# Kernel optimization log

Hardware: AMD Instinct MI355X
Metric: run time of the kernel (lower is better)

Reference implementation:

```python
"""Hybrid bidirectional encoder trunk (DEPTH layers) applied to two request batches that share one set of weights.

Each layer has parallel head groups over one mixing width of 1024. A single combined input projection of the
residual stream x has its columns split among three token mixers, and all of them read the same x:
  A  differential attention, 4 heads (two softmax maps per head, learned lambda, per-head RMSNorm)
  B  multi-head latent attention, 6 heads (low-rank q / kv latents, decoupled shared rotary key)
  C  dilated sliding-window attention, 6 heads in 3 (window, dilation) groups (128,1) (512,4) (2048,16);
     keys are gathered by stride and the group outputs are weighted by their softmax denominators.
The head-group outputs are concatenated and passed through one output projection. After that come a DeepNorm
post-LayerNorm, a hierarchical mixture of SwiGLU experts (top-1 group, then top-2 experts inside it) and a
second DeepNorm post-LayerNorm.

Inputs:  x_prompt (BATCH, SEQ, D_MODEL), x_sample (DEC_BATCH, DEC_SEQ, D_MODEL), and the per-layer weights
         stacked on a leading DEPTH axis.
Outputs: (y_prompt (BATCH, SEQ, D_MODEL), y_sample (DEC_BATCH, DEC_SEQ, D_MODEL)).
"""
import math
import jax
import jax.numpy as jnp
from jax import lax
import numpy as np

D_MODEL = 1024
BATCH = 16
SEQ = 2048
DEPTH = 4
DEC_BATCH = 8
DEC_SEQ = 4096

HEAD_DIM = 64
ROPE_THETA = 10000.0
Q_BLOCK = 128
LN_EPS = 1e-5
RMS_EPS = 1e-6
NEG_INF = -1e30

A_HEADS = 4
A_HALF = HEAD_DIM // 2
A_W = A_HEADS * HEAD_DIM

B_HEADS = 6
B_Q_RANK = 256
B_KV_RANK = 128
B_NOPE = 64
B_ROPE = 32
B_V = 64
B_W = B_HEADS * B_V

C_GROUPS = ((128, 1), (512, 4), (2048, 16))
C_HPG = 2
C_HEADS = C_HPG * len(C_GROUPS)
C_W = C_HEADS * HEAD_DIM

COL_A = 3 * A_W
COL_B = B_Q_RANK + B_KV_RANK + B_ROPE
COL_C = 3 * C_W
IN_COLS = COL_A + COL_B + COL_C
MIX_W = A_W + B_W + C_W

N_GROUPS = 4
EXPERTS_PER_GROUP = 8
N_EXPERTS = N_GROUPS * EXPERTS_PER_GROUP
TOP_K_INNER = 2
D_EXPERT = 512
MOE_BLOCK = 128

DN_ALPHA = (2 * DEPTH) ** 0.25
DN_BETA = (8 * DEPTH) ** -0.25


def rope_tables(seq, dim):
    inv_freq = 1.0 / (ROPE_THETA ** (jnp.arange(0, dim, 2, dtype=jnp.float32) / dim))
    ang = jnp.arange(seq, dtype=jnp.float32)[:, None] * inv_freq[None, :]
    return jnp.cos(ang), jnp.sin(ang)


def apply_rope(x, cos, sin):
    shape = (1, x.shape[1]) + (1,) * (x.ndim - 3) + (cos.shape[-1],)
    c = cos.reshape(shape).astype(x.dtype)
    s = sin.reshape(shape).astype(x.dtype)
    x1, x2 = jnp.split(x, 2, axis=-1)
    return jnp.concatenate([x1 * c - x2 * s, x1 * s + x2 * c], axis=-1)


def layer_norm(x, g, b):
    xf = x.astype(jnp.float32)
    mu = jnp.mean(xf, axis=-1, keepdims=True)
    var = jnp.mean(jnp.square(xf - mu), axis=-1, keepdims=True)
    return ((xf - mu) * lax.rsqrt(var + LN_EPS) * g.astype(jnp.float32) + b.astype(jnp.float32)).astype(x.dtype)


def rms_norm(x, g):
    xf = x.astype(jnp.float32)
    ms = jnp.mean(jnp.square(xf), axis=-1, keepdims=True)
    return (xf * lax.rsqrt(ms + RMS_EPS) * g.astype(jnp.float32)).astype(x.dtype)


def to_query_blocks(t):
    b, s = t.shape[:2]
    return jnp.moveaxis(t.reshape((b, s // Q_BLOCK, Q_BLOCK) + t.shape[2:]), 1, 0)


def from_query_blocks(o):
    o = jnp.moveaxis(o, 0, 1)
    return o.reshape((o.shape[0], o.shape[1] * o.shape[2]) + o.shape[3:])


def differential_attention(q, k, v, lam):
    q = q * (A_HALF ** -0.5)

    def block(qb):
        s = jnp.einsum('bqhcd,bkhcd->bchqk', qb, k, preferred_element_type=jnp.float32)
        p = jax.nn.softmax(s, axis=-1)
        w = (p[:, 0] - lam * p[:, 1]).astype(v.dtype)
        return jnp.einsum('bhqk,bkhd->bqhd', w, v)

    return from_query_blocks(lax.map(block, to_query_blocks(q)))


def latent_attention(q_nope, q_rope, k_nope, k_rope, v):
    scale = (B_NOPE + B_ROPE) ** -0.5

    def block(args):
        qn, qr = args
        s = (jnp.einsum('bqhd,bkhd->bhqk', qn, k_nope, preferred_element_type=jnp.float32)
             + jnp.einsum('bqhr,bkr->bhqk', qr, k_rope, preferred_element_type=jnp.float32)) * scale
        p = jax.nn.softmax(s, axis=-1).astype(v.dtype)
        return jnp.einsum('bhqk,bkhd->bqhd', p, v)

    return from_query_blocks(lax.map(block, (to_query_blocks(q_nope), to_query_blocks(q_rope))))


def dilated_window_attention(q, k, v, r, side):
    b, s_len, h, d = q.shape
    L = s_len // r
    nb = -(-L // side)
    lp = nb * side

    def to_sub(t):
        return jnp.swapaxes(t.reshape(b, L, r, h, d), 1, 2).reshape(b * r, L, h, d)

    def from_sub(t):
        rest = t.shape[2:]
        return jnp.swapaxes(t.reshape((b, r, L) + rest), 1, 2).reshape((b, s_len) + rest)

    qs = to_sub(q * (d ** -0.5))
    qs = jnp.pad(qs, ((0, 0), (0, lp - L), (0, 0), (0, 0))).reshape(b * r, nb, side, h, d)
    pad_kv = ((0, 0), (side, lp - L + side), (0, 0), (0, 0))

    def windows(t):
        tb = jnp.pad(to_sub(t), pad_kv).reshape(b * r, nb + 2, side, h, d)
        return jnp.concatenate([tb[:, :-2], tb[:, 1:-1], tb[:, 2:]], axis=2)

    kw, vw = windows(k), windows(v)
    s = jnp.einsum('bnqhd,bnkhd->bnhqk', qs, kw, preferred_element_type=jnp.float32)
    qi = jnp.arange(side)[:, None]
    kt = jnp.arange(3 * side)[None, :]
    rel = kt - side - qi
    kidx = jnp.arange(nb)[:, None, None] * side + kt[None] - side
    valid = (jnp.abs(rel) <= side)[None] & (kidx >= 0) & (kidx < L)
    s = jnp.where(valid[None, :, None], s, NEG_INF)
    lse = jax.nn.logsumexp(s, axis=-1)
    p = jnp.exp(s - lse[..., None]).astype(v.dtype)
    o = jnp.einsum('bnhqk,bnkhd->bnqhd', p, vw).reshape(b * r, lp, h, d)[:, :L]
    lse = jnp.swapaxes(lse, 2, 3).reshape(b * r, lp, h)[:, :L]
    return from_sub(o), from_sub(lse)


def dilated_mixture_attention(q, k, v):
    outs, lses = [], []
    for g, (window, dil) in enumerate(C_GROUPS):
        hs = slice(g * C_HPG, (g + 1) * C_HPG)
        o, l = dilated_window_attention(q[:, :, hs], k[:, :, hs], v[:, :, hs], dil, window // (2 * dil))
        outs.append(o)
        lses.append(l)
    alpha = jax.nn.softmax(jnp.stack(lses), axis=0)
    return jnp.concatenate([o * a[..., None].astype(o.dtype) for o, a in zip(outs, alpha)], axis=2)


def expert_dispatch(xf, eid, ew, w1, w3, w2):
    n, d = xf.shape
    a = n * TOP_K_INNER
    e_flat = eid.reshape(a).astype(jnp.int32)
    order = jnp.argsort(e_flat)
    e_sorted = e_flat[order]
    counts = jnp.bincount(e_flat, length=N_EXPERTS).astype(jnp.int32)
    padded = (counts + MOE_BLOCK - 1) // MOE_BLOCK * MOE_BLOCK
    pad_end = jnp.cumsum(padded)
    pad_start = pad_end - padded
    start = jnp.cumsum(counts) - counts
    dest = pad_start[e_sorted] + jnp.arange(a, dtype=jnp.int32) - start[e_sorted]
    n_blocks = -(-(a + N_EXPERTS * (MOE_BLOCK - 1)) // MOE_BLOCK)
    p_len = n_blocks * MOE_BLOCK
    slot_tok = jnp.full((p_len,), n, jnp.int32).at[dest].set((order // TOP_K_INNER).astype(jnp.int32))
    slot_w = jnp.zeros((p_len,), xf.dtype).at[dest].set(ew.reshape(a)[order].astype(xf.dtype))
    blk_start = jnp.arange(n_blocks, dtype=jnp.int32) * MOE_BLOCK
    blk_exp = jnp.minimum(jnp.searchsorted(pad_end, blk_start, side='right'), N_EXPERTS - 1)
    x_pad = jnp.concatenate([xf, jnp.zeros((1, d), xf.dtype)], axis=0)

    def run(args):
        tok, e = args
        xb = x_pad[tok]
        hid = jax.nn.silu(xb @ w1[e]) * (xb @ w3[e])
        return hid @ w2[e]

    yb = lax.map(run, (slot_tok.reshape(n_blocks, MOE_BLOCK), blk_exp)).reshape(p_len, d)
    y = jnp.zeros((n + 1, d), xf.dtype).at[slot_tok].add(yb * slot_w[:, None])
    return y[:n]


def hierarchical_moe(x, w_coarse, w_fine, w1, w3, w2):
    b, s, d = x.shape
    xf = x.reshape(b * s, d)
    cl = jnp.einsum('nd,dg->ng', xf, w_coarse).astype(jnp.float32)
    cp = jax.nn.softmax(cl, axis=-1)
    grp = jnp.argmax(cl, axis=-1)
    pg = jnp.take_along_axis(cp, grp[:, None], axis=1)[:, 0]
    fl = jnp.einsum('nd,gde->nge', xf, w_fine).astype(jnp.float32)
    fl = jnp.take_along_axis(fl, grp[:, None, None], axis=1)[:, 0]
    tv, ti = lax.top_k(fl, TOP_K_INNER)
    tw = jax.nn.softmax(tv, axis=-1) * pg[:, None]
    eid = grp[:, None] * EXPERTS_PER_GROUP + ti
    return expert_dispatch(xf, eid, tw, w1, w3, w2).reshape(b, s, d)


def encoder_layer(x, layer_idx, rope_a, rope_b, rope_c, w_in, lam_vecs, subln_g, q_norm_g, w_uq,
                  kv_norm_g, w_ukv, w_out, ln1_g, ln1_b, w_coarse, w_fine, w1, w3, w2, ln2_g, ln2_b):
    b, s, _ = x.shape
    h = x @ w_in
    h_a, h_b, h_c = jnp.split(h, [COL_A, COL_A + COL_B], axis=-1)

    qa, ka, va = jnp.split(h_a, 3, axis=-1)
    qa = apply_rope(qa.reshape(b, s, A_HEADS, 2, A_HALF), *rope_a)
    ka = apply_rope(ka.reshape(b, s, A_HEADS, 2, A_HALF), *rope_a)
    va = va.reshape(b, s, A_HEADS, HEAD_DIM)
    lam_init = 0.8 - 0.6 * math.exp(-0.3 * layer_idx)
    lv = lam_vecs.astype(jnp.float32)
    lam = jnp.exp(jnp.sum(lv[0] * lv[1])) - jnp.exp(jnp.sum(lv[2] * lv[3])) + lam_init
    oa = rms_norm(differential_attention(qa, ka, va, lam), subln_g) * (1.0 - lam_init)

    c_q, c_kv, k_rope = jnp.split(h_b, [B_Q_RANK, B_Q_RANK + B_KV_RANK], axis=-1)
    qb = (rms_norm(c_q, q_norm_g) @ w_uq).reshape(b, s, B_HEADS, B_NOPE + B_ROPE)
    q_nope, q_rope = jnp.split(qb, [B_NOPE], axis=-1)
    kvb = (rms_norm(c_kv, kv_norm_g) @ w_ukv).reshape(b, s, B_HEADS, B_NOPE + B_V)
    k_nope, vb = jnp.split(kvb, [B_NOPE], axis=-1)
    ob = latent_attention(q_nope, apply_rope(q_rope, *rope_b), k_nope, apply_rope(k_rope, *rope_b), vb)

    qc, kc, vc = [t.reshape(b, s, C_HEADS, HEAD_DIM) for t in jnp.split(h_c, 3, axis=-1)]
    oc = dilated_mixture_attention(apply_rope(qc, *rope_c), apply_rope(kc, *rope_c), vc)

    mix = jnp.concatenate([oa.reshape(b, s, A_W), ob.reshape(b, s, B_W), oc.reshape(b, s, C_W)], axis=-1) @ w_out
    x = layer_norm(DN_ALPHA * x + mix, ln1_g, ln1_b)
    x = layer_norm(DN_ALPHA * x + hierarchical_moe(x, w_coarse, w_fine, w1, w3, w2), ln2_g, ln2_b)
    return x


def setup_inputs(seed: int = 0) -> dict:
    key = jax.random.key(seed)
    ks = jax.random.split(key, 20)
    f32 = jnp.float32

    def nrm(k, shape, scale):
        return jax.random.normal(k, shape, f32) * scale

    in_scale = np.concatenate([
        np.ones(2 * A_W), np.full(A_W, DN_BETA),
        np.ones(COL_B),
        np.ones(2 * C_W), np.full(C_W, DN_BETA)]).astype(np.float32)
    ukv_scale = np.tile(np.concatenate([np.ones(B_NOPE), np.full(B_V, DN_BETA)]), B_HEADS).astype(np.float32)
    return {
        'x_prompt': nrm(ks[0], (BATCH, SEQ, D_MODEL), 1.0),
        'x_sample': nrm(ks[1], (DEC_BATCH, DEC_SEQ, D_MODEL), 1.0),
        'w_in': nrm(ks[2], (DEPTH, D_MODEL, IN_COLS), D_MODEL ** -0.5) * in_scale,
        'diff_lambda': nrm(ks[3], (DEPTH, 4, A_HALF), 0.1),
        'diff_subln': 1.0 + nrm(ks[4], (DEPTH, HEAD_DIM), 0.1),
        'mla_q_norm': 1.0 + nrm(ks[5], (DEPTH, B_Q_RANK), 0.1),
        'mla_w_uq': nrm(ks[6], (DEPTH, B_Q_RANK, B_HEADS * (B_NOPE + B_ROPE)), B_Q_RANK ** -0.5),
        'mla_kv_norm': 1.0 + nrm(ks[7], (DEPTH, B_KV_RANK), 0.1),
        'mla_w_ukv': nrm(ks[8], (DEPTH, B_KV_RANK, B_HEADS * (B_NOPE + B_V)), B_KV_RANK ** -0.5) * ukv_scale,
        'w_out': nrm(ks[9], (DEPTH, MIX_W, D_MODEL), MIX_W ** -0.5 * DN_BETA),
        'ln1_g': 1.0 + nrm(ks[10], (DEPTH, D_MODEL), 0.1),
        'ln1_b': nrm(ks[11], (DEPTH, D_MODEL), 0.02),
        'moe_w_coarse': nrm(ks[12], (DEPTH, D_MODEL, N_GROUPS), D_MODEL ** -0.5),
        'moe_w_fine': nrm(ks[13], (DEPTH, N_GROUPS, D_MODEL, EXPERTS_PER_GROUP), D_MODEL ** -0.5),
        'moe_w1': nrm(ks[14], (DEPTH, N_EXPERTS, D_MODEL, D_EXPERT), D_MODEL ** -0.5),
        'moe_w3': nrm(ks[15], (DEPTH, N_EXPERTS, D_MODEL, D_EXPERT), D_MODEL ** -0.5 * DN_BETA),
        'moe_w2': nrm(ks[16], (DEPTH, N_EXPERTS, D_EXPERT, D_MODEL), D_EXPERT ** -0.5 * DN_BETA),
        'ln2_g': 1.0 + nrm(ks[17], (DEPTH, D_MODEL), 0.1),
        'ln2_b': nrm(ks[18], (DEPTH, D_MODEL), 0.02),
    }


def reference(x_prompt, x_sample, w_in, diff_lambda, diff_subln, mla_q_norm, mla_w_uq, mla_kv_norm,
              mla_w_ukv, w_out, ln1_g, ln1_b, moe_w_coarse, moe_w_fine, moe_w1, moe_w3, moe_w2, ln2_g, ln2_b):
    def trunk(x):
        s = x.shape[1]
        rope_a = rope_tables(s, A_HALF)
        rope_b = rope_tables(s, B_ROPE)
        rope_c = rope_tables(s, HEAD_DIM)
        for l in range(DEPTH):
            x = encoder_layer(x, l, rope_a, rope_b, rope_c, w_in[l], diff_lambda[l], diff_subln[l],
                              mla_q_norm[l], mla_w_uq[l], mla_kv_norm[l], mla_w_ukv[l], w_out[l],
                              ln1_g[l], ln1_b[l], moe_w_coarse[l], moe_w_fine[l], moe_w1[l], moe_w3[l],
                              moe_w2[l], ln2_g[l], ln2_b[l])
        return x

    y_prompt = trunk(x_prompt)
    y_sample = trunk(x_sample)
    return (y_prompt, y_sample)
```

## Files before the change

kernel.hip:

```cpp
#include <hip/hip_runtime.h>
#include <cstdio>
#include <cstdint>

#ifndef OPT_ATTN
#define OPT_ATTN 1
#endif
#ifndef OPT_GEMM
#define OPT_GEMM 1
#endif
#ifndef MK_ONE_LAUNCH
#define MK_ONE_LAUNCH 1
#endif

#define GAS __attribute__((address_space(1)))
#define LAS __attribute__((address_space(3)))
typedef unsigned short bf16_t;
typedef short bf16x8 __attribute__((ext_vector_type(8)));
typedef float f32x4 __attribute__((ext_vector_type(4)));
typedef float f32x2 __attribute__((ext_vector_type(2)));
typedef float f32x16 __attribute__((ext_vector_type(16)));
typedef unsigned u32x4 __attribute__((ext_vector_type(4)));
typedef unsigned u32x2 __attribute__((ext_vector_type(2)));
typedef GAS unsigned gu32;
#define RLX_AGENT __ATOMIC_RELAXED, __HIP_MEMORY_SCOPE_AGENT
#define LDS_WAIT() asm volatile("s_waitcnt lgkmcnt(0)" ::: "memory")
#define VM_WAIT() asm volatile("s_waitcnt vmcnt(0)" ::: "memory")
#define MFMA32(a, b, c) __builtin_amdgcn_mfma_f32_32x32x16_bf16(a, b, c, 0, 0, 0)

__device__ __forceinline__ unsigned f2bf(float f) { unsigned u = __builtin_bit_cast(unsigned, f); return (u + 0x7fffu + ((u >> 16) & 1u)) >> 16; }
__device__ __forceinline__ unsigned pk2(float lo, float hi) { typedef float f2_ __attribute__((ext_vector_type(2))); typedef __bf16 b2_ __attribute__((ext_vector_type(2))); f2_ v = {lo, hi}; b2_ b = __builtin_convertvector(v, b2_); return __builtin_bit_cast(unsigned, b); }
__device__ __forceinline__ float bf2f(unsigned short b) { return __builtin_bit_cast(float, (unsigned)b << 16); }
__device__ __forceinline__ int crow(int r, int hi) { return (r & 3) + 8 * (r >> 2) + 4 * hi; }
template <int K> __device__ __forceinline__ float shx(float v) { static_assert(K < 32, "xor 32: use xsum32 / xmax32 / xpair32"); return __uint_as_float((unsigned)__builtin_amdgcn_ds_swizzle((int)__float_as_uint(v), (K << 10) | 0x1f)); }
__device__ __forceinline__ float xsum32(float v) { auto rr = __builtin_amdgcn_permlane32_swap(__float_as_uint(v), __float_as_uint(v), false, false); return __uint_as_float(rr[0]) + __uint_as_float(rr[1]); }
__device__ __forceinline__ float xmax32(float v) { auto rr = __builtin_amdgcn_permlane32_swap(__float_as_uint(v), __float_as_uint(v), false, false); return fmaxf(__uint_as_float(rr[0]), __uint_as_float(rr[1])); }
__device__ __forceinline__ float xpair32(float lo, float hi) { auto rr = __builtin_amdgcn_permlane32_swap(__float_as_uint(lo), __float_as_uint(hi), false, false); return __uint_as_float(rr[0]) + __uint_as_float(rr[1]); }
__device__ __forceinline__ float wave_sum(float v) {
    v += shx<1>(v); v += shx<2>(v); v += shx<4>(v); v += shx<8>(v); v += shx<16>(v);
    return xsum32(v);
}
__device__ __forceinline__ float fast_exp2(float x) { return __builtin_amdgcn_exp2f(x); }

constexpr int NTOK = 65536, DM = 1024, DEPTH = 4;
constexpr int NTOK_P = 32768;
constexpr int HP = 2560;
constexpr int HC_AQ = 0, HC_AK = 256, HC_AV = 512, HC_CQ_LAT = 768, HC_CKV = 1024, HC_KROPE = 1152, HC_CQ = 1280, HC_CK = 1664, HC_CV = 2048;
constexpr int QBP = 768, KVP = 768;
constexpr int MIX_A = 0, MIX_B = 256, MIX_C = 640;
constexpr int NEXP = 32, DEXP = 512;
constexpr float LOG2E = 1.4426950408889634f;
constexpr float SC_A = 0.17677669529663687f * LOG2E;
constexpr float SC_B = 0.10206207261596575f * LOG2E;
constexpr float SC_C = 0.125f * LOG2E;
constexpr float DN_ALPHA = 1.681792830507429f;
constexpr float LN_EPS = 1e-5f, RMS_EPS = 1e-6f;

constexpr size_t MiB = 1u << 20;
constexpr size_t WS_CTL = 0, CTL_ZERO_BYTES = 64 * 1024;
constexpr size_t WS_ROPE32 = 4 * MiB;
constexpr size_t WS_ROPE64 = 5 * MiB;
constexpr size_t WS_WIN = 8 * MiB;
constexpr size_t WS_WOUT = 28 * MiB;
constexpr size_t WS_WUQ = 36 * MiB;
constexpr size_t WS_WUKV = 38 * MiB;
constexpr size_t WS_W13 = 40 * MiB;
constexpr size_t WS_W2 = 104 * MiB;
constexpr size_t WS_XB = 136 * MiB;
constexpr size_t WS_H = 264 * MiB;
constexpr size_t WS_QB = 584 * MiB;
constexpr size_t WS_KVB = 680 * MiB;
constexpr size_t WS_MIX = 776 * MiB;
constexpr size_t WS_RSTD = 904 * MiB;
constexpr size_t WS_LSEC = 905 * MiB;
constexpr size_t WS_TW = 907 * MiB;
constexpr size_t WS_LIST = 908 * MiB;
constexpr size_t WS_LW = 924 * MiB;
constexpr size_t WS_END = 940 * MiB;
constexpr size_t WS_HID = WS_H;
constexpr size_t WS_YB = WS_H + 136 * MiB;
static_assert(WS_YB + 256 * MiB <= WS_KVB + 96 * MiB, "YB overlay");
constexpr int LIST_CAP = 131072;
constexpr int CW_TMO = 0;
constexpr int CW_CNT = 64;
constexpr int CW_BAR = 4096;

constexpr int RING_BYTES = 131072;
constexpr int MISC_OFF = RING_BYTES + 320;
constexpr int LDS_BYTES = 147456;
constexpr int NWAVES = 8, NTHREADS = 512;

#define XB_TMO      128
#define XB_XCNT(j)  (256  + 64 * (j))
#define XB_XSUB(j)  (1280 + 64 * (j))
#define XB_XGEN(j)  (2304 + 64 * (j))
#define XB_TOP      3328
#define XB_TOPGEN   3392
#define XCD_BAR_WORDS 3456
#define XB_SPIN_CAP (1u << 22)
__device__ __forceinline__ unsigned xb_ld(unsigned* p)              { return __hip_atomic_load(p, __ATOMIC_RELAXED, __HIP_MEMORY_SCOPE_AGENT); }
__device__ __forceinline__ unsigned xb_add(unsigned* p, unsigned v) { return __hip_atomic_fetch_add(p, v, __ATOMIC_RELAXED, __HIP_MEMORY_SCOPE_AGENT); }
__device__ __forceinline__ unsigned xb_xcc_id() { return (unsigned)__builtin_amdgcn_s_getreg((3 << 11) | 20) & 0xFu; }
#define XB_SPIN(cond, bar) do { unsigned _sp = 0; while (cond) { __builtin_amdgcn_s_sleep(1); \
    if ((++_sp & 255u) == 0u) { if (xb_ld(&(bar)[XB_TMO])) break; if (_sp > XB_SPIN_CAP) { atomicAdd(&(bar)[XB_TMO], 1u); break; } } } } while (0)
struct XcdBarrier { unsigned* bar; unsigned x; volatile LAS unsigned* st; };
__device__ __forceinline__ XcdBarrier xcd_barrier_post(unsigned* bar, volatile LAS unsigned* st) {
    XcdBarrier b; b.bar = bar; b.x = xb_xcc_id(); b.st = st;
    if (threadIdx.x == 0) (void)xb_add(&bar[XB_XCNT(b.x)], 1u);
    return b;
}
__device__ __forceinline__ void xcd_barrier_complete(unsigned* bar, unsigned x, unsigned& nloc, unsigned& nx) {
    const unsigned G = gridDim.x * gridDim.y * gridDim.z;
    unsigned sum, cnt, mine, sp = 0u;
    for (;;) {
        sum = 0u; cnt = 0u; mine = 0u;
#pragma unroll
        for (unsigned j = 0; j < 16; ++j) { const unsigned c = xb_ld(&bar[XB_XCNT(j)]); sum += c; cnt += (c > 0u) ? 1u : 0u; mine = (j == x) ? c : mine; }
        if (sum == G) break;
        __builtin_amdgcn_s_sleep(1);
        if ((++sp & 255u) == 0u) { if (xb_ld(&bar[XB_TMO])) break; if (sp > XB_SPIN_CAP) { atomicAdd(&bar[XB_TMO], 1u); break; } }
    }
    nloc = mine > 0u ? mine : 1u; nx = cnt > 0u ? cnt : 1u;
}
__device__ __forceinline__ void xcd_barrier(const XcdBarrier& b) {
    asm volatile("s_waitcnt vmcnt(0)" ::: "memory");
    __syncthreads();
    if (threadIdx.x == 0) {
        unsigned* bar = b.bar;
        __builtin_amdgcn_s_waitcnt(0);
        unsigned nloc = b.st[0], nx = b.st[1];
        if (nloc == 0u) { xcd_barrier_complete(bar, b.x, nloc, nx); b.st[0] = nloc; b.st[1] = nx; }
        const unsigned old = xb_add(&bar[XB_XSUB(b.x)], 1u);
        const unsigned gen = old / nloc;
        if (old + 1u == (gen + 1u) * nloc) {
            __builtin_amdgcn_fence(__ATOMIC_RELEASE, "agent");
            asm volatile("s_waitcnt vmcnt(0)" ::: "memory");
            const unsigned og = xb_add(&bar[XB_TOP], 1u);
            const unsigned tg = og / nx;
            if (og + 1u == (tg + 1u) * nx) xb_add(&bar[XB_TOPGEN], 1u);
            else XB_SPIN(xb_ld(&bar[XB_TOPGEN]) == tg, bar);
            __builtin_amdgcn_fence(__ATOMIC_ACQUIRE, "agent");
            xb_add(&bar[XB_XGEN(b.x)], 1u);
            asm volatile("s_waitcnt vmcnt(0)" ::: "memory");
        } else {
            XB_SPIN(xb_ld(&bar[XB_XGEN(b.x)]) == gen, bar);
            __builtin_amdgcn_fence(__ATOMIC_ACQUIRE, "agent");
            asm volatile("s_waitcnt vmcnt(0)" ::: "memory");
        }
    }
    __syncthreads();
}

struct Args {
    const float* x_prompt; const float* x_sample; const float* w_in; const float* diff_lambda; const float* diff_subln; const float* mla_q_norm; const float* mla_w_uq;
    const float* mla_kv_norm; const float* mla_w_ukv; const float* w_out; const float* ln1_g; const float* ln1_b; const float* moe_w_coarse; const float* moe_w_fine;
    const float* moe_w1; const float* moe_w3; const float* moe_w2; const float* ln2_g; const float* ln2_b;
    float* out; unsigned char* ws; int ph_lo, ph_hi, use_bar, pad;
};
struct Frame {
    LAS unsigned char* lds; unsigned char* ldsg;
    int tid, lane, wave, G, gw, NGW, bid;
    gu32* ctl; unsigned char* ws;
};
__device__ __forceinline__ void launder(Frame& F) {
    int wv = F.wave; asm volatile("" : "+s"(wv)); F.wave = wv;
    int t; asm volatile("v_mbcnt_lo_u32_b32 %0, -1, 0\n\tv_mbcnt_hi_u32_b32 %0, -1, %0" : "=v"(t)); F.lane = t; F.tid = wv * 64 + t;
    int b = (int)blockIdx.x; asm volatile("" : "+s"(b)); F.bid = b; F.gw = b * NWAVES + F.wave;
    unsigned char* w = F.ws; asm volatile("" : "+s"(w)); F.ws = w; F.ctl = (gu32*)(w + WS_CTL);
}
struct SeqInfo { int base, len, pos; };
__device__ __forceinline__ SeqInfo seqinfo(int m) { SeqInfo s; if (m < NTOK_P) { s.base = m & ~2047; s.len = 2048; } else { s.base = m & ~4095; s.len = 4096; } s.pos = m - s.base; return s; }

template <class ColMap>
__device__ __forceinline__ void transpose_item(const float* W, int N, bf16_t* WT, int ldd, LAS float* scr, int k0, int n0, const ColMap& cm, const float* kscale, int lane) {
    const int sc = cm(n0 + (lane & 31));
#pragma unroll 8
    for (int i = 0; i < 32; ++i) { const int kk = 2 * i + (lane >> 5); float v = 0.f; if (sc >= 0) { v = W[(size_t)(k0 + kk) * N + sc]; if (kscale) v *= kscale[k0 + kk]; } scr[kk * 33 + (lane & 31)] = v; }
    LDS_WAIT(); asm volatile("" ::: "memory");
    const int c = lane & 7;
#pragma unroll
    for (int j = 0; j < 4; ++j) { const int n = (lane >> 3) + 8 * j; const LAS float* s = scr + (8 * c) * 33 + n;
        u32x4 o; o.x = pk2(s[0 * 33], s[1 * 33]); o.y = pk2(s[2 * 33], s[3 * 33]); o.z = pk2(s[4 * 33], s[5 * 33]); o.w = pk2(s[6 * 33], s[7 * 33]);
        *(u32x4*)(WT + (size_t)(n0 + n) * ldd + k0 + 8 * c) = o; }
    LDS_WAIT(); asm volatile("" ::: "memory");
}
__device__ __forceinline__ void transpose_item_v4(const float* Wsrc, int N, bf16_t* WTdst, int ldd, LAS float* scr, int lane) {
    const int c4 = (lane & 7) * 4, kr = lane >> 3;
    f32x4 t[8];
#pragma unroll
    for (int i = 0; i < 8; ++i) t[i] = *(const f32x4*)(Wsrc + (size_t)(i * 8 + kr) * N + c4);
#pragma unroll
    for (int i = 0; i < 8; ++i) { const int kk = i * 8 + kr; scr[(c4 + 0) * 65 + kk] = t[i].x; scr[(c4 + 1) * 65 + kk] = t[i].y; scr[(c4 + 2) * 65 + kk] = t[i].z; scr[(c4 + 3) * 65 + kk] = t[i].w; }
    LDS_WAIT(); asm volatile("" ::: "memory");
    const int c = lane & 7;
#pragma unroll
    for (int j = 0; j < 4; ++j) { const int n = (lane >> 3) + 8 * j; const LAS float* p = scr + n * 65 + 8 * c;
        u32x4 o; o.x = pk2(p[0], p[1]); o.y = pk2(p[2], p[3]); o.z = pk2(p[4], p[5]); o.w = pk2(p[6], p[7]);
        *(u32x4*)(WTdst + (size_t)n * ldd + 8 * c) = o; }
    LDS_WAIT(); asm volatile("" ::: "memory");
}
struct WinMap {
    __device__ __forceinline__ int operator()(int n) const {
        if (n < 512) { const int t = n & 31; return (n & ~31) + (t >> 1) + 16 * (t & 1); }
        if (n < 1152) return n;
        if (n < 1184) { const int t = n - 1152; return 1152 + (t >> 1) + 16 * (t & 1); }
        if (n < 1280) return -1;
        if (n < 2048) { const int u = n - 1280, t = u & 63; return 1184 + (u & ~63) + (t >> 1) + 32 * (t & 1); }
        if (n < 2432) return 1952 + (n - 2048);
        return -1;
    }
};
struct UqMap { __device__ __forceinline__ int operator()(int n) const { if (n >= 576) return -1; const int h = n / 96, t = n - 96 * h; if (t < 64) return n; const int u = t - 64; return 96 * h + 64 + (u >> 1) + 16 * (u & 1); } };
struct IdMap { __device__ __forceinline__ int operator()(int n) const { return n; } };
struct W13Map { __device__ __forceinline__ int operator()(int n) const { return (n >> 8) * 128 + (n & 127); } };

__device__ __forceinline__ void p0_prologue(Frame& F, const Args& a) {
    LAS float* scr = (LAS float*)(F.lds + F.wave * 16384);
    { float2* r32 = (float2*)(F.ws + WS_ROPE32); float2* r64 = (float2*)(F.ws + WS_ROPE64);
      for (int i = F.gw * 64 + F.lane; i < 4096 * 16; i += F.NGW * 64) { const int pos = i >> 4, j = i & 15; const float inv = 1.0f / powf(10000.0f, (float)(2 * j) / 32.0f); const float ang = (float)pos * inv; r32[i] = make_float2(cosf(ang), sinf(ang)); }
      for (int i = F.gw * 64 + F.lane; i < 4096 * 32; i += F.NGW * 64) { const int pos = i >> 5, j = i & 31; const float inv = 1.0f / powf(10000.0f, (float)(2 * j) / 64.0f); const float ang = (float)pos * inv; r64[i] = make_float2(cosf(ang), sinf(ang)); } }
    constexpr int I_WIN = (1024 / 64) * (2560 / 32), I_WOUT = (1024 / 64) * (1024 / 32), I_UQ = (256 / 64) * (768 / 32), I_UKV = (256 / 64) * (768 / 32);
    constexpr int PER_L = I_WIN + I_WOUT + I_UQ + I_UKV;
    for (int it = F.gw; it < DEPTH * PER_L; it += F.NGW) {
        const int l = it / PER_L; int r = it - l * PER_L;
        if (r < I_WIN) { const int kb = r / 80, nb = r % 80; transpose_item(a.w_in + (size_t)l * 1024 * 2336, 2336, (bf16_t*)(F.ws + WS_WIN) + (size_t)l * 2560 * 1024, 1024, scr, kb * 64, nb * 32, WinMap(), nullptr, F.lane); continue; } r -= I_WIN;
        if (r < I_WOUT) { const int kb = r / 32, nb = r % 32; transpose_item(a.w_out + (size_t)l * 1024 * 1024, 1024, (bf16_t*)(F.ws + WS_WOUT) + (size_t)l * 1024 * 1024, 1024, scr, kb * 64, nb * 32, IdMap(), nullptr, F.lane); continue; } r -= I_WOUT;
        if (r < I_UQ) { const int kb = r / 24, nb = r % 24; transpose_item(a.mla_w_uq + (size_t)l * 256 * 576, 576, (bf16_t*)(F.ws + WS_WUQ) + (size_t)l * 768 * 256, 256, scr, kb * 64, nb * 32, UqMap(), a.mla_q_norm + l * 256, F.lane); continue; } r -= I_UQ;
        { const int kb = r / 24, nb = r % 24; bf16_t* dst = (bf16_t*)(F.ws + WS_WUKV) + (size_t)l * 768 * 256;
          if (kb < 2) transpose_item(a.mla_w_ukv + (size_t)l * 128 * 768, 768, dst, 256, scr, kb * 64, nb * 32, IdMap(), a.mla_kv_norm + l * 128, F.lane);
          else { const int c = F.lane & 7;
#pragma unroll
              for (int j = 0; j < 4; ++j) { const int n = (F.lane >> 3) + 8 * j; *(u32x4*)(dst + (size_t)(nb * 32 + n) * 256 + kb * 64 + 8 * c) = (u32x4){0u, 0u, 0u, 0u}; } } }
    }
    bf16_t* XB = (bf16_t*)(F.ws + WS_XB);
    for (int m = F.gw; m < NTOK; m += F.NGW) {
        const float* src = (m < NTOK_P) ? a.x_prompt + (size_t)m * DM : a.x_sample + (size_t)(m - NTOK_P) * DM;
#pragma unroll
        for (int j = 0; j < 4; ++j) { const f32x4 v = *((const f32x4*)src + F.lane + 64 * j);
            u32x2 w; w.x = pk2(v.x, v.y); w.y = pk2(v.z, v.w); *((u32x2*)(XB + (size_t)m * DM) + F.lane + 64 * j) = w; }
    }
}

template <class Epi, class RowMap>
__device__ __forceinline__ void sg_tile(const bf16_t* A, int lda, const bf16_t* B0, const bf16_t* B1, int ldb, int K, int m0, int c0, const Epi& E, const RowMap& RM, int lane) {
    const int r32 = lane & 31, hi = lane >> 5;
    const bf16_t* ap = A + (size_t)RM.src(m0 + r32) * lda + 8 * hi;
    const bf16_t* b0p = B0 + (size_t)r32 * ldb + 8 * hi;
    const bf16_t* b1p = B1 + (size_t)r32 * ldb + 8 * hi;
    f32x16 acc0 = {}, acc1 = {};
#pragma unroll 4
    for (int k = 0; k < K; k += 16) {
        const bf16x8 af = *(const bf16x8*)(ap + k), bf0 = *(const bf16x8*)(b0p + k), bf1 = *(const bf16x8*)(b1p + k);
        acc0 = MFMA32(bf0, af, acc0); acc1 = MFMA32(bf1, af, acc1);
    }
#pragma unroll
    for (int g = 0; g < 4; ++g) { const f32x4 v0 = {acc0[4 * g], acc0[4 * g + 1], acc0[4 * g + 2], acc0[4 * g + 3]}, v1 = {acc1[4 * g], acc1[4 * g + 1], acc1[4 * g + 2], acc1[4 * g + 3]};
        E.put(m0 + r32, c0, 8 * g + 4 * hi, v0, v1); }
}
struct IdRows { __device__ __forceinline__ int src(int m) const { return m; } };

__device__ __forceinline__ void store_bf8(bf16_t* p, f32x4 a, f32x4 b) { u32x4 w; w.x = pk2(a.x, a.y); w.y = pk2(a.z, a.w); w.z = pk2(b.x, b.y); w.w = pk2(b.z, b.w); *(u32x4*)p = w; }
__device__ __forceinline__ void store_bf4(bf16_t* p, f32x4 v) { u32x2 w; w.x = pk2(v.x, v.y); w.y = pk2(v.z, v.w); *(u32x2*)p = w; }
struct EpiH {
    static constexpr bool INPLACE = false;
    static constexpr bool PERM = true;
    bf16_t* H; const float2* rope32; const float2* rope64;
    __device__ __forceinline__ f32x4 xf(int pos, int col, f32x4 v) const {
        if (col < 512 || (col >= HC_KROPE && col < HC_KROPE + 32)) {
            const int j0 = (col & 31) >> 1; const f32x4 cs = *(const f32x4*)(rope32 + pos * 16 + j0);
            f32x4 o; o.x = v.x * cs.x - v.y * cs.y; o.y = v.x * cs.y + v.y * cs.x; o.z = v.z * cs.z - v.w * cs.w; o.w = v.z * cs.w + v.w * cs.z;
            if (col < 256) o = o * SC_A; v = o;
        } else if (col >= HC_CQ && col < HC_CV) {
            const int j0 = ((col - HC_CQ) & 63) >> 1; const f32x4 cs = *(const f32x4*)(rope64 + pos * 32 + j0);
            f32x4 o; o.x = v.x * cs.x - v.y * cs.y; o.y = v.x * cs.y + v.y * cs.x; o.z = v.z * cs.z - v.w * cs.w; o.w = v.z * cs.w + v.w * cs.z;
            if (col < HC_CK) o = o * SC_C; v = o;
        }
        return v;
    }
    __device__ __forceinline__ void put4(int row, int col, f32x4 v) const { store_bf4(H + (size_t)row * HP + col, xf(seqinfo(row).pos, col, v)); }
    __device__ __forceinline__ void put(int row, int c0, int cc, f32x4 v0, f32x4 v1) const { put4(row, c0 + cc, v0); put4(row, c0 + 32 + cc, v1); }
    template <class U> __device__ __forceinline__ void put8(const U&, int row, int col, f32x4 v0, f32x4 v1) const { const int pos = seqinfo(row).pos; store_bf8(H + (size_t)row * HP + col, xf(pos, col, v0), xf(pos, col + 4, v1)); }
    struct Pre { f32x4 c0, c1; };
    __device__ __forceinline__ static f32x4 rot(f32x4 v, f32x4 cs) { f32x4 o; o.x = v.x * cs.x - v.y * cs.y; o.y = v.x * cs.y + v.y * cs.x; o.z = v.z * cs.z - v.w * cs.w; o.w = v.z * cs.w + v.w * cs.z; return o; }
    template <class U> __device__ __forceinline__ Pre pre(const U&, int row, int col) const { Pre p; p.c0 = (f32x4){0.f, 0.f, 0.f, 0.f}; p.c1 = p.c0; const int pos = seqinfo(row).pos;
        if (col < 512 || (col >= HC_KROPE && col < HC_KROPE + 32)) { const f32x4* t = (const f32x4*)(rope32 + pos * 16 + ((col & 31) >> 1)); p.c0 = t[0]; p.c1 = t[1]; }
        else if (col >= HC_CQ && col < HC_CV) { const f32x4* t = (const f32x4*)(rope64 + pos * 32 + (((col - HC_CQ) & 63) >> 1)); p.c0 = t[0]; p.c1 = t[1]; }
        return p; }
    template <class U> __device__ __forceinline__ void fin8(const U&, int row, int col, f32x4 v0, f32x4 v1, const Pre& p) const {
        if (col < 512 || (col >= HC_KROPE && col < HC_KROPE + 32)) { v0 = rot(v0, p.c0); v1 = rot(v1, p.c1); if (col < 256) { v0 = v0 * SC_A; v1 = v1 * SC_A; } }
        else if (col >= HC_CQ && col < HC_CV) { v0 = rot(v0, p.c0); v1 = rot(v1, p.c1); if (col < HC_CK) { v0 = v0 * SC_C; v1 = v1 * SC_C; } }
        store_bf8(H + (size_t)row * HP + col, v0, v1); }
};
struct EpiUQ {
    static constexpr bool INPLACE = false;
    static constexpr bool PERM = true;
    bf16_t* Q; const float* rstd; const float2* rope32;
    __device__ __forceinline__ f32x4 xf(int row, int col, f32x4 v, float rs) const {
        v = v * rs;
        const int t = col % 96;
        if (t >= 64) { const int pos = seqinfo(row).pos; const int j0 = (t - 64) >> 1; const f32x4 cs = *(const f32x4*)(rope32 + pos * 16 + j0);
            f32x4 o; o.x = v.x * cs.x - v.y * cs.y; o.y = v.x * cs.y + v.y * cs.x; o.z = v.z * cs.z - v.w * cs.w; o.w = v.z * cs.w + v.w * cs.z; v = o; }
        return v * SC_B;
    }
    __device__ __forceinline__ void put4(int row, int col, f32x4 v) const { if (col >= 576) return; store_bf4(Q + (size_t)row * QBP + col, xf(row, col, v, rstd[2 * row])); }
    template <class U> __device__ __forceinline__ void put8(const U&, int row, int col, f32x4 v0, f32x4 v1) const { if (col >= 576) return; const float rs = rstd[2 * row]; store_bf8(Q + (size_t)row * QBP + col, xf(row, col, v0, rs), xf(row, col + 4, v1, rs)); }
    __device__ __forceinline__ void put(int row, int c0, int cc, f32x4 v0, f32x4 v1) const { put4(row, c0 + cc, v0); put4(row, c0 + 32 + cc, v1); }
    struct Pre { float rs; f32x4 c0, c1; };
    template <class U> __device__ __forceinline__ Pre pre(const U&, int row, int col) const { Pre p; p.rs = rstd[2 * row]; p.c0 = (f32x4){0.f, 0.f, 0.f, 0.f}; p.c1 = p.c0;
        if (col < 576 && (col % 96) >= 64) { const f32x4* t = (const f32x4*)(rope32 + seqinfo(row).pos * 16 + (((col % 96) - 64) >> 1)); p.c0 = t[0]; p.c1 = t[1]; }
        return p; }
    template <class U> __device__ __forceinline__ void fin8(const U&, int row, int col, f32x4 v0, f32x4 v1, const Pre& p) const { if (col >= 576) return;
        v0 = v0 * p.rs; v1 = v1 * p.rs; if ((col % 96) >= 64) { v0 = EpiH::rot(v0, p.c0); v1 = EpiH::rot(v1, p.c1); }
        store_bf8(Q + (size_t)row * QBP + col, v0 * SC_B, v1 * SC_B); }
};
struct EpiUKV {
    static constexpr bool INPLACE = false;
    static constexpr bool PERM = true;
    bf16_t* KV; const float* rstd;
    template <class U> __device__ __forceinline__ void put8(const U&, int row, int col, f32x4 v0, f32x4 v1) const { const float rs = rstd[2 * row + 1]; store_bf8(KV + (size_t)row * KVP + col, v0 * rs, v1 * rs); }
    __device__ __forceinline__ void put4(int row, int col, f32x4 v) const { store_bf4(KV + (size_t)row * KVP + col, v * rstd[2 * row + 1]); }
    __device__ __forceinline__ void put(int row, int c0, int cc, f32x4 v0, f32x4 v1) const { put4(row, c0 + cc, v0); put4(row, c0 + 32 + cc, v1); }
    struct Pre { float rs; };
    template <class U> __device__ __forceinline__ Pre pre(const U&, int row, int) const { Pre p; p.rs = rstd[2 * row + 1]; return p; }
    template <class U> __device__ __forceinline__ void fin8(const U&, int row, int col, f32x4 v0, f32x4 v1, const Pre& p) const { store_bf8(KV + (size_t)row * KVP + col, v0 * p.rs, v1 * p.rs); }
};
struct EpiRes {
    static constexpr bool INPLACE = true;
    static constexpr bool PERM = false;
    float* X; const float* xp; const float* xs; float* D;
    template <class U> __device__ __forceinline__ void put4(const U&, int row, int col, f32x4 v) const { put4(row, col, v); }
    __device__ __forceinline__ void put4(int row, int col, f32x4 v) const {
        const f32x4* p = (const f32x4*)(X + (size_t)row * DM + col);
        const f32x4 r = xp ? *(const f32x4*)(((row < NTOK_P) ? xp + (size_t)row * DM : xs + (size_t)(row - NTOK_P) * DM) + col) : *p;
        *(f32x4*)(D + (size_t)row * DM + col) = r * DN_ALPHA + v; }
    __device__ __forceinline__ void put(int row, int c0, int cc, f32x4 v0, f32x4 v1) const { put4(row, c0 + cc, v0); put4(row, c0 + 32 + cc, v1); }
    struct Pre { f32x4 a, b; };
    template <class U> __device__ __forceinline__ Pre pre(const U&, int row, int col) const { Pre p;
        const float* src = xp ? ((row < NTOK_P) ? xp + (size_t)row * DM : xs + (size_t)(row - NTOK_P) * DM) : X + (size_t)row * DM;
        p.a = *(const f32x4*)(src + col); p.b = *(const f32x4*)(src + col + 16); return p; }
    template <class U> __device__ __forceinline__ void fin4x2(const U&, int row, int col, f32x4 v0, f32x4 v1, const Pre& p) const {
        *(f32x4*)(D + (size_t)row * DM + col) = p.a * DN_ALPHA + v0; *(f32x4*)(D + (size_t)row * DM + col + 16) = p.b * DN_ALPHA + v1; }
};
__device__ __forceinline__ float silu_f(float x) { return x / (1.0f + __expf(-x)); }
struct EpiHid {
    static constexpr bool INPLACE = false;
    static constexpr bool PERM = true;
    bf16_t* HID;
    __device__ __forceinline__ f32x4 act(f32x4 g, f32x4 u) const { f32x4 o; o.x = silu_f(g.x) * u.x; o.y = silu_f(g.y) * u.y; o.z = silu_f(g.z) * u.z; o.w = silu_f(g.w) * u.w; return o; }
    template <class U> __device__ __forceinline__ void putp8(const U&, int row, int col, f32x4 g0, f32x4 g1, f32x4 u0, f32x4 u1) const { store_bf8(HID + (size_t)row * DEXP + col, act(g0, u0), act(g1, u1)); }
    __device__ __forceinline__ void putp(int row, int col, f32x4 g, f32x4 u) const { f32x4 o; o.x = silu_f(g.x) * u.x; o.y = silu_f(g.y) * u.y; o.z = silu_f(g.z) * u.z; o.w = silu_f(g.w) * u.w; store_bf4(HID + (size_t)row * DEXP + col, o); }
    __device__ __forceinline__ void put(int row, int c0, int cc, f32x4 v0, f32x4 v1) const { putp(row, c0 + cc, v0, v1); }
};
struct EpiY {
    static constexpr bool INPLACE = false;
    bf16_t* YB; const float* tw; const int* list; int seg0, cnt;
    __device__ __forceinline__ void put4(int row, int col, f32x4 v) const { const int r = row - seg0; if (r >= cnt) return; const int a = list[r]; store_bf4(YB + (size_t)a * DM + col, v * tw[a]); }
    __device__ __forceinline__ void put(int row, int c0, int cc, f32x4 v0, f32x4 v1) const { put4(row, c0 + cc, v0); put4(row, c0 + 32 + cc, v1); }
};

struct EpiYO {
    static constexpr bool INPLACE = false;
    static constexpr bool PERM = true;
    bf16_t* YB; const float* tw; const int* list; const LAS int* seg; const float* lw;
    template <class U> __device__ __forceinline__ void put8(const U& u, int row, int col, f32x4 v0, f32x4 v1) const {
        const int r = row - __builtin_amdgcn_readfirstlane(seg[u.e]); if (r >= __builtin_amdgcn_readfirstlane(seg[33 + u.e])) return; const int a = list[(size_t)u.e * LIST_CAP + r]; const float w = tw[a]; store_bf8(YB + (size_t)a * DM + col, v0 * w, v1 * w); }
    struct Pre { int a; float w; };
    template <class U> __device__ __forceinline__ Pre pre(const U& u, int row, int) const { Pre p; p.a = -1; p.w = 0.f;
        const int r = row - __builtin_amdgcn_readfirstlane(seg[u.e]); if (r < __builtin_amdgcn_readfirstlane(seg[33 + u.e])) { p.a = list[(size_t)u.e * LIST_CAP + r]; p.w = lw[(size_t)u.e * LIST_CAP + r]; } return p; }
    template <class U> __device__ __forceinline__ void fin8(const U&, int, int col, f32x4 v0, f32x4 v1, const Pre& p) const { if (p.a >= 0) store_bf8(YB + (size_t)p.a * DM + col, v0 * p.w, v1 * p.w); }
};
template <class Epi>
__device__ __forceinline__ void sg_phase(Frame& F, const bf16_t* A, int lda, const bf16_t* Bt, int ldb, int M, int N, int K, const Epi& E) {
    const int nN = N / 64, items = (M / 32) * nN;
    for (int it = F.gw; it < items; it += F.NGW) { const int mt = it / nN, nt = it - mt * nN;
        sg_tile(A, lda, Bt + (size_t)(nt * 64) * ldb, Bt + (size_t)(nt * 64 + 32) * ldb, ldb, K, mt * 32, nt * 64, E, IdRows(), F.lane); }
}


namespace pg8 {
constexpr int BM = 256, BK = 64, HALF = 128, HTB = HALF * BK * 2, NXCD = 8, WGM = 8;
__host__ __device__ __forceinline__ int lds_byte(int r, int c) { const int st = (r >> 4) * 2 + (c >> 5), rr = r & 15, cc = c & 31, ob = rr * 64 + cc * 2; return st * 1024 + (ob ^ (((ob >> 9) & 1) << 5)); }
__host__ __device__ __forceinline__ void stage_rc(int b, int& R, int& C) { const int st = b / 1024, sb = b % 1024, swz = sb ^ (((sb >> 9) & 1) << 5); R = (st >> 1) * 16 + swz / 64; C = (st & 1) * 32 + (swz % 64) / 2; }
__host__ __device__ __forceinline__ int perm32(int rho) { const int n = rho >> 4, i = rho & 15; return 8 * (i >> 2) + 4 * n + (i & 3); }
struct Unit { int pm, pn, e; const char* a; const char* b; };
__device__ __forceinline__ bool order_next(int i, int G, int c, int nM, int nN, int& pm, int& pn) {
    const int nwg = nM * nN; const long L = (long)i * G + c; if (L >= nwg) return false;
    int wgid = (int)L; { const int q = nwg / NXCD, r = nwg % NXCD, xcd = wgid % NXCD, off = wgid / NXCD; wgid = (xcd < r ? xcd * (q + 1) : r * (q + 1) + (xcd - r) * q) + off; }
    const int nig = WGM * nN, gid = wgid / nig, fm = gid * WGM, gsz = (nM - fm) < WGM ? (nM - fm) : WGM;
    pm = fm + ((wgid % nig) % gsz); pn = (wgid % nig) / gsz; return true;
}
struct DenseSched {
    const char* A; const char* Bt; int nM, nN, G, c; size_t tstepA, tstepB;
    __device__ __forceinline__ void init(const bf16_t* A_, int lda, const bf16_t* Bt_, int M, int N, int K, int G_, int c_) { A = (const char*)A_; Bt = (const char*)Bt_; nM = M / BM; nN = N / BM; G = G_; c = c_; tstepA = (size_t)BM * lda * 2; tstepB = (size_t)BM * K * 2; }
    __device__ __forceinline__ bool next(int i, Unit& u) const { if (!order_next(i, G, c, nM, nN, u.pm, u.pn)) return false; u.e = 0; u.a = A + (size_t)u.pm * tstepA; u.b = Bt + (size_t)u.pn * tstepB; return true; }
    __device__ __forceinline__ unsigned arow(const Unit&, int) const { return 0u; }
};
struct PanelSched {
    const char* A; const char* Bt; int pm, nN; size_t tstepB;
    __device__ __forceinline__ void init(const bf16_t* A_, int lda, const bf16_t* Bt_, int pm_, int N, int K) { pm = pm_; nN = N / BM; A = (const char*)A_ + (size_t)pm_ * BM * lda * 2; Bt = (const char*)Bt_; tstepB = (size_t)BM * K * 2; }
    __device__ __forceinline__ bool next(int i, Unit& u) const { if (i >= nN) return false; u.pm = pm; int pn = i + (pm % nN); if (pn >= nN) pn -= nN; u.pn = pn; u.e = 0; u.a = A; u.b = Bt + (size_t)pn * tstepB; return true; }
    __device__ __forceinline__ unsigned arow(const Unit&, int) const { return 0u; }
};
template <class Epi, bool PAIR> struct EpiApply;
template <class Epi, class Sched, bool GATHER, bool PAIR>
__device__ __forceinline__ void gemm_phase(LAS unsigned char* lds, int tid, int K, int lda, const Sched& S, const Epi& E) {
    const int wid = __builtin_amdgcn_readfirstlane(tid >> 6), lane = tid & 63, wr = wid >> 2, wc = wid & 3, fr = lane & 15, fq = lane >> 4;
    const int nt = K / BK;
    unsigned voffA[2], voffB[2]; int RA[2], CA[2];
#pragma unroll
    for (int i = 0; i < 2; ++i) { int R, C; stage_rc(tid * 16 + i * 8192, R, C); const int Rb = Epi::PERM ? ((R & ~31) + perm32(R & 31)) : R; RA[i] = R; CA[i] = C;
        voffA[i] = (unsigned)(R * lda + C) * 2u; voffB[i] = (unsigned)(Rb * K + C) * 2u; }
    const size_t kstep = (size_t)(BK * 2);
    const size_t hstepA = (size_t)HALF * lda * 2, hstepB = (size_t)HALF * K * 2;
    const unsigned ldsw = (unsigned)wid * 1024u;
    const int aoff = lds_byte(wr * 64 + fr, fq * 8), boff = lds_byte(wc * 32 + fr, fq * 8);
#define PG8_SA(b, h) (((b) * 2 + (h)) * HTB)
#define PG8_SB(b, h) ((4 + (b) * 2 + (h)) * HTB)
#define PG8_STAGE(bufoff, gbase, voff) do { _Pragma("unroll") for (int _i = 0; _i < 2; ++_i) \
        __builtin_amdgcn_global_load_lds((const unsigned*)((const char*)(gbase) + (voff)[_i]), (LAS unsigned*)(lds + (bufoff) + ldsw + _i * 8192), 16, 0, 0); } while (0)
#define PG8_STAGE_A(bufoff, ab, vg, h, koff) do { if (GATHER) { PG8_STAGE(bufoff, (ab) + (koff), (vg)[h]); } else { PG8_STAGE(bufoff, (ab) + (h) * hstepA + (koff), voffA); } } while (0)
#define PG8_LDA(dst, b, h) do { _Pragma("unroll") for (int m = 0; m < 4; ++m) _Pragma("unroll") for (int k = 0; k < 2; ++k) dst[m][k] = *(const LAS bf16x8*)(lds + PG8_SA(b, h) + aoff + m * 2048 + k * 1024); } while (0)
#define PG8_LDB(dst, b, h) do { _Pragma("unroll") for (int n = 0; n < 2; ++n) _Pragma("unroll") for (int k = 0; k < 2; ++k) dst[n][k] = *(const LAS bf16x8*)(lds + PG8_SB(b, h) + boff + n * 2048 + k * 1024); } while (0)
#define PG8_MMA(ai, bj, At, Bt) do { __builtin_amdgcn_s_setprio(1); _Pragma("unroll") for (int m = 0; m < 4; ++m) _Pragma("unroll") for (int n = 0; n < 2; ++n) _Pragma("unroll") for (int k = 0; k < 2; ++k) \
        acc[ai][bj][m][n] = __builtin_amdgcn_mfma_f32_16x16x32_bf16(Bt[n][k], At[m][k], acc[ai][bj][m][n], 0, 0, 0); __builtin_amdgcn_s_setprio(0); } while (0)
#define PG8_WAIT_V(n) asm volatile("s_waitcnt vmcnt(" #n ")" ::: "memory")
#define PG8_WAIT_L(n) asm volatile("s_waitcnt lgkmcnt(" #n ")" ::: "memory")
#define PG8_BAR __builtin_amdgcn_s_barrier()
#define PG8_SCHED __builtin_amdgcn_sched_barrier(0)
    Unit cur, nxt; int ui = 0;
    if (!S.next(0, cur)) return;
    f32x4 acc[2][2][4][2];
#pragma unroll
    for (int a = 0; a < 2; ++a)
#pragma unroll
        for (int b = 0; b < 2; ++b)
#pragma unroll
            for (int m = 0; m < 4; ++m)
#pragma unroll
                for (int n = 0; n < 2; ++n) acc[a][b][m][n] = (f32x4){0.f, 0.f, 0.f, 0.f};
    bf16x8 At[4][2], B0[2][2], B1[2][2];
    unsigned vgc[2][2] = {{0u, 0u}, {0u, 0u}}, vgn[2][2] = {{0u, 0u}, {0u, 0u}};
    if (GATHER) {
#pragma unroll
        for (int h = 0; h < 2; ++h)
#pragma unroll
            for (int i = 0; i < 2; ++i) vgc[h][i] = S.arow(cur, h * HALF + RA[i]) * (unsigned)(lda * 2) + (unsigned)CA[i] * 2u;
    }
    const char* cA = cur.a; const char* cB = cur.b;
    PG8_STAGE(PG8_SB(0, 0), cB, voffB); PG8_STAGE(PG8_SB(0, 1), cB + hstepB, voffB); PG8_STAGE_A(PG8_SA(0, 0), cA, vgc, 0, 0); PG8_STAGE_A(PG8_SA(0, 1), cA, vgc, 1, 0);
    if (wr == 1) PG8_BAR;
    PG8_WAIT_V(2); PG8_BAR;
    PG8_STAGE(PG8_SB(1, 0), cB + kstep, voffB); PG8_STAGE_A(PG8_SA(1, 0), cA, vgc, 0, kstep); PG8_STAGE(PG8_SB(1, 1), cB + hstepB + kstep, voffB);
    PG8_WAIT_V(6); PG8_BAR;
    for (;;) {
        const bool has_next = S.next(ui + 1, nxt);
        const char* nA = has_next ? nxt.a : cA; const char* nB = has_next ? nxt.b : cB;
        if (GATHER) {
#pragma unroll
            for (int h = 0; h < 2; ++h)
#pragma unroll
                for (int i = 0; i < 2; ++i) vgn[h][i] = has_next ? (S.arow(nxt, h * HALF + RA[i]) * (unsigned)(lda * 2) + (unsigned)CA[i] * 2u) : vgc[h][i];
        }
#pragma clang loop unroll(disable)
        for (int t = 0; t < nt; t += 2) {
            const bool last = (t == nt - 2);
            const size_t k1 = (size_t)(t + 1) * kstep;
            const char* a2 = last ? nA : cA; const char* b2 = last ? nB : cB + (size_t)(t + 2) * kstep; const size_t ka2 = last ? 0 : (size_t)(t + 2) * kstep;
            const char* b3 = b2 + kstep; const size_t ka3 = ka2 + kstep;
            unsigned v2[2][2];
#pragma unroll
            for (int h = 0; h < 2; ++h)
#pragma unroll
                for (int i = 0; i < 2; ++i) v2[h][i] = last ? vgn[h][i] : vgc[h][i];
            PG8_LDB(B0, 0, 0); PG8_LDB(B1, 0, 1); PG8_SCHED; PG8_LDA(At, 0, 0); PG8_STAGE_A(PG8_SA(1, 1), cA, vgc, 1, k1);
            PG8_WAIT_V(8); PG8_WAIT_L(0); PG8_BAR; PG8_MMA(0, 0, At, B0); PG8_MMA(0, 1, At, B1); PG8_BAR; PG8_SCHED;
            PG8_LDA(At, 0, 1); PG8_STAGE(PG8_SB(0, 0), b2, voffB); PG8_STAGE(PG8_SB(0, 1), b2 + hstepB, voffB); PG8_STAGE_A(PG8_SA(0, 0), a2, v2, 0, ka2);
            PG8_WAIT_V(8); PG8_WAIT_L(0); PG8_BAR; PG8_MMA(1, 0, At, B0); PG8_MMA(1, 1, At, B1); PG8_BAR; PG8_SCHED;
            PG8_LDB(B0, 1, 0); PG8_LDB(B1, 1, 1); PG8_SCHED; PG8_LDA(At, 1, 0); PG8_STAGE_A(PG8_SA(0, 1), a2, v2, 1, ka2);
            PG8_WAIT_V(8); PG8_WAIT_L(0); PG8_BAR; PG8_MMA(0, 0, At, B0); PG8_MMA(0, 1, At, B1); PG8_BAR; PG8_SCHED;
            PG8_LDA(At, 1, 1); PG8_STAGE(PG8_SB(1, 0), b3, voffB); PG8_STAGE(PG8_SB(1, 1), b3 + hstepB, voffB); PG8_STAGE_A(PG8_SA(1, 0), a2, v2, 0, ka3);
            PG8_WAIT_V(8); PG8_WAIT_L(0); PG8_BAR; PG8_MMA(1, 0, At, B0); PG8_MMA(1, 1, At, B1); PG8_BAR; PG8_SCHED;
        }
        if (wr == 0) PG8_BAR;
        { int fr_ = fr, fq_ = fq; asm volatile("" : "+v"(fr_), "+v"(fq_));
          EpiApply<Epi, PAIR>::run(E, acc, cur, wr, wc, fr_, fq_);
#ifdef PROBE_DUP_EPI
          if (!Epi::INPLACE) { asm volatile("" : "+v"(fr_), "+v"(fq_)); EpiApply<Epi, PAIR>::run(E, acc, cur, wr, wc, fr_, fq_); }
#endif
          }
        if (!has_next) break;
#pragma unroll
        for (int a = 0; a < 2; ++a)
#pragma unroll
            for (int b = 0; b < 2; ++b)
#pragma unroll
                for (int m = 0; m < 4; ++m)
#pragma unroll
                    for (int n = 0; n < 2; ++n) acc[a][b][m][n] = (f32x4){0.f, 0.f, 0.f, 0.f};
        cur = nxt; cA = nA; cB = nB; ++ui;
        if (GATHER) {
#pragma unroll
            for (int h = 0; h < 2; ++h)
#pragma unroll
                for (int i = 0; i < 2; ++i) vgc[h][i] = vgn[h][i];
        }
        if (wr == 1) PG8_BAR;
    }
    PG8_WAIT_V(0);
    PG8_BAR;
#undef PG8_SA
#undef PG8_SB
#undef PG8_STAGE
#undef PG8_STAGE_A
#undef PG8_LDA
#undef PG8_LDB
#undef PG8_MMA
#undef PG8_WAIT_V
#undef PG8_WAIT_L
#undef PG8_BAR
#undef PG8_SCHED
}
template <class Epi> struct EpiApply<Epi, false> {
    static __device__ __forceinline__ void run(const Epi& E, const f32x4 (&acc)[2][2][4][2], const Unit& u, int wr, int wc, int fr, int fq) {
#pragma unroll
        for (int ai = 0; ai < 2; ++ai) {
            typename Epi::Pre pre[4][2];
#pragma unroll
            for (int m = 0; m < 4; ++m) { const int row = u.pm * BM + ai * HALF + wr * 64 + m * 16 + fr;
#pragma unroll
                for (int bj = 0; bj < 2; ++bj) pre[m][bj] = E.pre(u, row, u.pn * BM + bj * HALF + wc * 32 + (Epi::PERM ? 8 : 4) * fq); }
#pragma unroll
            for (int m = 0; m < 4; ++m) { const int row = u.pm * BM + ai * HALF + wr * 64 + m * 16 + fr;
#pragma unroll
                for (int bj = 0; bj < 2; ++bj) {
                    if constexpr (Epi::PERM) E.fin8(u, row, u.pn * BM + bj * HALF + wc * 32 + 8 * fq, acc[ai][bj][m][0], acc[ai][bj][m][1], pre[m][bj]);
                    else E.fin4x2(u, row, u.pn * BM + bj * HALF + wc * 32 + 4 * fq, acc[ai][bj][m][0], acc[ai][bj][m][1], pre[m][bj]); } }
        }
    }
};
template <class Epi> struct EpiApply<Epi, true> {
    static __device__ __forceinline__ void run(const Epi& E, const f32x4 (&acc)[2][2][4][2], const Unit& u, int wr, int wc, int fr, int fq) {
#pragma unroll
        for (int ai = 0; ai < 2; ++ai)
#pragma unroll
            for (int m = 0; m < 4; ++m) { const int row = u.pm * BM + ai * HALF + wr * 64 + m * 16 + fr;
                E.putp8(u, row, u.pn * HALF + wc * 32 + 8 * fq, acc[ai][0][m][0], acc[ai][0][m][1], acc[ai][1][m][0], acc[ai][1][m][1]); }
    }
};
}

__device__ __forceinline__ void rowstat_pass(Frame& F, int r_first, int r_stride, int r_end) {
    const bf16_t* H = (const bf16_t*)(F.ws + WS_H); float* rstd = (float*)(F.ws + WS_RSTD);
    for (int m = r_first; m < r_end; m += r_stride) {
        const bf16_t* hr = H + (size_t)m * HP;
        const u32x2 q = *((const u32x2*)(hr + HC_CQ_LAT) + F.lane);
        const unsigned kv = *((const unsigned*)(hr + HC_CKV) + F.lane);
        float a0 = bf2f(q.x & 0xffff), a1 = bf2f(q.x >> 16), a2 = bf2f(q.y & 0xffff), a3 = bf2f(q.y >> 16), b0 = bf2f(kv & 0xffff), b1 = bf2f(kv >> 16);
        const float sq = wave_sum(a0 * a0 + a1 * a1 + a2 * a2 + a3 * a3), sk = wave_sum(b0 * b0 + b1 * b1);
        if (F.lane == 0) { rstd[2 * m] = 1.0f / sqrtf(sq * (1.0f / 256.0f) + RMS_EPS); rstd[2 * m + 1] = 1.0f / sqrtf(sk * (1.0f / 128.0f) + RMS_EPS); }
    }
}
__device__ __forceinline__ void red8(float (&v)[8], int lane) {
    float a[4], b[2], c;
#pragma unroll
    for (int i = 0; i < 4; ++i) a[i] = xpair32(v[i], v[i + 4]);
    { const bool up = (lane & 16) != 0;
#pragma unroll
      for (int i = 0; i < 2; ++i) { const float send = up ? a[i] : a[i + 2], keep = up ? a[i + 2] : a[i]; b[i] = keep + shx<16>(send); } }
    { const bool up = (lane & 8) != 0; const float send = up ? b[0] : b[1], keep = up ? b[1] : b[0]; c = keep + shx<8>(send); }
    c += shx<4>(c); c += shx<2>(c); c += shx<1>(c);
#pragma unroll
    for (int i = 0; i < 8; ++i) v[i] = __uint_as_float(__builtin_amdgcn_readlane(__float_as_uint(c), ((i >> 2) & 1) * 32 + ((i >> 1) & 1) * 16 + (i & 1) * 8));
}
__device__ __forceinline__ void red4(float (&v)[4], int lane) {
    float a[2], c;
#pragma unroll
    for (int i = 0; i < 2; ++i) a[i] = xpair32(v[i], v[i + 2]);
    { const bool up = (lane & 16) != 0; const float send = up ? a[0] : a[1], keep = up ? a[1] : a[0]; c = keep + shx<16>(send); }
    c += shx<8>(c); c += shx<4>(c); c += shx<2>(c); c += shx<1>(c);
#pragma unroll
    for (int i = 0; i < 4; ++i) v[i] = __uint_as_float(__builtin_amdgcn_readlane(__float_as_uint(c), ((i >> 1) & 1) * 32 + (i & 1) * 16));
}
__device__ __forceinline__ void ln1_route_pass(Frame& F, const Args& a, int layer, int r_first, int r_stride, int r_end) {
    bf16_t* XB = (bf16_t*)(F.ws + WS_XB); float* tw = (float*)(F.ws + WS_TW); int* list = (int*)(F.ws + WS_LIST);
    const float* g = a.ln1_g + layer * DM; const float* bb = a.ln1_b + layer * DM;
    const float* wc = a.moe_w_coarse + (size_t)layer * DM * 4; const float* wf = a.moe_w_fine + (size_t)layer * 4 * DM * 8;
    for (int q = F.tid; q < 4 * 1024 * 2; q += NTHREADS) { const int hf = q & 1, k = (q >> 1) & 1023, gg = q >> 11; const int l = (k & 255) >> 2, e = k & 3, j = k >> 8;
        *(LAS f32x4*)(F.lds + (size_t)(gg * 2048 + ((j * 4 + e) * 2 + hf) * 64 + l) * 16) = *((const f32x4*)wf + q); }
    f32x4 wcr[4][4];
#pragma unroll
    for (int j = 0; j < 4; ++j)
#pragma unroll
        for (int e = 0; e < 4; ++e) wcr[j][e] = *(const f32x4*)(wc + (size_t)(4 * F.lane + 256 * j + e) * 4);
    __syncthreads();
    LAS int* lcnt = (LAS int*)(F.lds + RING_BYTES + 1024); LAS int* lbase = lcnt + 32; LAS int* rec_er = lcnt + 64; LAS int* rec_a = rec_er + 512; LAS float* rec_w = (LAS float*)(rec_a + 512); float* lw = (float*)(F.ws + WS_LW);
  for (int c_first = r_first; c_first < r_end; c_first += 32 * r_stride) {
    const int c_end = (c_first + 32 * r_stride < r_end) ? c_first + 32 * r_stride : r_end;
    if (F.tid < 32) lcnt[F.tid] = 0;
    for (int q = F.tid; q < 512; q += NTHREADS) rec_a[q] = -1;
    __syncthreads();
    f32x4 vn[2][4];
#pragma unroll
    for (int rr = 0; rr < 2; ++rr) { const int mm = c_first + rr * r_stride; if (mm < c_end) {
#pragma unroll
        for (int j = 0; j < 4; ++j) vn[rr][j] = *((const f32x4*)(a.out + (size_t)mm * DM) + F.lane + 64 * j); } }
    for (int m0 = c_first; m0 < c_end; m0 += 2 * r_stride) {
        f32x4 vc[2][4];
#pragma unroll
        for (int rr = 0; rr < 2; ++rr)
#pragma unroll
            for (int j = 0; j < 4; ++j) vc[rr][j] = vn[rr][j];
#pragma unroll
        for (int rr = 0; rr < 2; ++rr) { const int mm = m0 + (2 + rr) * r_stride; if (mm < c_end) {
#pragma unroll
            for (int j = 0; j < 4; ++j) vn[rr][j] = *((const f32x4*)(a.out + (size_t)mm * DM) + F.lane + 64 * j); } }
#pragma unroll
      for (int rr = 0; rr < 2; ++rr) { const int m = m0 + rr * r_stride; if (m < c_end) {
        f32x4 v[4]; float s = 0.f;
#pragma unroll
        for (int j = 0; j < 4; ++j) { v[j] = vc[rr][j]; s += (v[j].x + v[j].y) + (v[j].z + v[j].w); }
        const float mean = wave_sum(s) * (1.f / DM); float s2 = 0.f;
#pragma unroll
        for (int j = 0; j < 4; ++j) { v[j] = v[j] - mean; s2 += (v[j].x * v[j].x + v[j].y * v[j].y) + (v[j].z * v[j].z + v[j].w * v[j].w); }
        const float rs = 1.f / sqrtf(wave_sum(s2) * (1.f / DM) + LN_EPS);
        float cl[4] = {0.f, 0.f, 0.f, 0.f};
#pragma unroll
        for (int j = 0; j < 4; ++j) { const int c = 4 * F.lane + 256 * j; const f32x4 gg = *(const f32x4*)(g + c), bv = *(const f32x4*)(bb + c); v[j] = v[j] * rs * gg + bv;
            u32x2 w; w.x = pk2(v[j].x, v[j].y); w.y = pk2(v[j].z, v[j].w); *((u32x2*)(XB + (size_t)m * DM) + F.lane + 64 * j) = w;
#pragma unroll
            for (int e = 0; e < 4; ++e) { const f32x4 w4 = wcr[j][e]; const float xe = v[j][e]; cl[0] += xe * w4.x; cl[1] += xe * w4.y; cl[2] += xe * w4.z; cl[3] += xe * w4.w; } }
        red4(cl, F.lane);
        int grp = 0; float cm = cl[0];
#pragma unroll
        for (int e = 1; e < 4; ++e) if (cl[e] > cm) { cm = cl[e]; grp = e; }
        float den = 0.f;
#pragma unroll
        for (int e = 0; e < 4; ++e) den += __expf(cl[e] - cm);
        const float pg = 1.0f / den;
        grp = __builtin_amdgcn_readfirstlane(grp);
        const LAS f32x4* wl = (const LAS f32x4*)(F.lds) + grp * 2048 + F.lane;
        float fl[8] = {0.f, 0.f, 0.f, 0.f, 0.f, 0.f, 0.f, 0.f};
#pragma unroll
        for (int j = 0; j < 4; ++j)
#pragma unroll
            for (int e = 0; e < 4; ++e) { const f32x4 wa = wl[((j * 4 + e) * 2) * 64], wb = wl[((j * 4 + e) * 2 + 1) * 64]; const float xe = v[j][e];
                fl[0] += xe * wa.x; fl[1] += xe * wa.y; fl[2] += xe * wa.z; fl[3] += xe * wa.w; fl[4] += xe * wb.x; fl[5] += xe * wb.y; fl[6] += xe * wb.z; fl[7] += xe * wb.w; }
        red8(fl, F.lane);
        int i0 = 0; float v0 = fl[0];
#pragma unroll
        for (int e = 1; e < 8; ++e) if (fl[e] > v0) { v0 = fl[e]; i0 = e; }
        int i1 = -1; float v1 = -3.0e38f;
#pragma unroll
        for (int e = 0; e < 8; ++e) if (e != i0 && fl[e] > v1) { v1 = fl[e]; i1 = e; }
        const float e1 = __expf(v1 - v0), w0 = pg / (1.0f + e1), w1 = pg * e1 / (1.0f + e1);
        if (F.lane < 2) { const int e = grp * 8 + (F.lane == 0 ? i0 : i1); const int a_id = 2 * m + F.lane;
            const int lr = __hip_atomic_fetch_add(lcnt + e, 1, __ATOMIC_RELAXED, __HIP_MEMORY_SCOPE_WORKGROUP);
            const int ri = (((m - c_first) / r_stride) * NWAVES + F.wave) * 2 + F.lane;
            rec_er[ri] = (e << 16) | lr; rec_a[ri] = a_id; rec_w[ri] = (F.lane == 0) ? w0 : w1; tw[a_id] = (F.lane == 0) ? w0 : w1; }
          } }
    }
    __syncthreads();
    if (F.tid < 32) { const int n = lcnt[F.tid]; lbase[F.tid] = n ? (int)__hip_atomic_fetch_add(F.ctl + CW_CNT + layer * 64 + F.tid, (unsigned)n, RLX_AGENT) : 0; }
    __syncthreads();
    for (int q = F.tid; q < 512; q += NTHREADS) { const int aid = rec_a[q]; if (aid >= 0) { const int er = rec_er[q], e = er >> 16; const size_t li = (size_t)e * LIST_CAP + lbase[e] + (er & 0xffff); list[li] = aid; lw[li] = rec_w[q]; } }
    __syncthreads();
  }
    __syncthreads();
}
__device__ __forceinline__ void ln2_pass(Frame& F, const Args& a, int layer, int r_first, int r_stride, int r_end) {
    bf16_t* XB = (bf16_t*)(F.ws + WS_XB); const bf16_t* YB = (const bf16_t*)(F.ws + WS_YB);
    const float* g = a.ln2_g + layer * DM; const float* bb = a.ln2_b + layer * DM; const float* g1 = a.ln1_g + layer * DM; const float* b1 = a.ln1_b + layer * DM;
    f32x4 xn[2][4]; u32x2 pn[2][4], qn[2][4];
#define LN2_LOAD(rr, mm) do { const bf16_t* y0_ = YB + (size_t)(2 * (mm)) * DM; _Pragma("unroll") for (int j = 0; j < 4; ++j) { xn[rr][j] = *((const f32x4*)(a.out + (size_t)(mm) * DM) + F.lane + 64 * j); \
        pn[rr][j] = *((const u32x2*)y0_ + F.lane + 64 * j); qn[rr][j] = *((const u32x2*)(y0_ + DM) + F.lane + 64 * j); } } while (0)
#pragma unroll
    for (int rr = 0; rr < 2; ++rr) { const int mm = r_first + rr * r_stride; if (mm < r_end) LN2_LOAD(rr, mm); }
    for (int m0 = r_first; m0 < r_end; m0 += 2 * r_stride) {
        f32x4 xc[2][4]; u32x2 pc[2][4], qc[2][4];
#pragma unroll
        for (int rr = 0; rr < 2; ++rr)
#pragma unroll
            for (int j = 0; j < 4; ++j) { xc[rr][j] = xn[rr][j]; pc[rr][j] = pn[rr][j]; qc[rr][j] = qn[rr][j]; }
#pragma unroll
        for (int rr = 0; rr < 2; ++rr) { const int mm = m0 + (2 + rr) * r_stride; if (mm < r_end) LN2_LOAD(rr, mm); }
#pragma unroll
        for (int rr = 0; rr < 2; ++rr) { const int m = m0 + rr * r_stride; if (m < r_end) {
            float* xr = a.out + (size_t)m * DM;
            f32x4 v[4]; float s = 0.f;
            { float s1 = 0.f;
#pragma unroll
              for (int j = 0; j < 4; ++j) { v[j] = xc[rr][j]; s1 += (v[j].x + v[j].y) + (v[j].z + v[j].w); }
              const float mean1 = wave_sum(s1) * (1.f / DM); float q1 = 0.f;
#pragma unroll
              for (int j = 0; j < 4; ++j) { v[j] = v[j] - mean1; q1 += (v[j].x * v[j].x + v[j].y * v[j].y) + (v[j].z * v[j].z + v[j].w * v[j].w); }
              const float rs1 = 1.f / sqrtf(wave_sum(q1) * (1.f / DM) + LN_EPS);
#pragma unroll
              for (int j = 0; j < 4; ++j) { const int c = 4 * F.lane + 256 * j; xc[rr][j] = v[j] * rs1 * *(const f32x4*)(g1 + c) + *(const f32x4*)(b1 + c); } }
#pragma unroll
            for (int j = 0; j < 4; ++j) { v[j] = xc[rr][j] * DN_ALPHA; const u32x2 p = pc[rr][j], q = qc[rr][j];
                v[j].x += bf2f(p.x & 0xffff) + bf2f(q.x & 0xffff); v[j].y += bf2f(p.x >> 16) + bf2f(q.x >> 16); v[j].z += bf2f(p.y & 0xffff) + bf2f(q.y & 0xffff); v[j].w += bf2f(p.y >> 16) + bf2f(q.y >> 16);
                s += (v[j].x + v[j].y) + (v[j].z + v[j].w); }
            const float mean = wave_sum(s) * (1.f / DM); float s2 = 0.f;
#pragma unroll
            for (int j = 0; j < 4; ++j) { v[j] = v[j] - mean; s2 += (v[j].x * v[j].x + v[j].y * v[j].y) + (v[j].z * v[j].z + v[j].w * v[j].w); }
            const float rs = 1.f / sqrtf(wave_sum(s2) * (1.f / DM) + LN_EPS);
#pragma unroll
            for (int j = 0; j < 4; ++j) { const int c = 4 * F.lane + 256 * j; const f32x4 gg = *(const f32x4*)(g + c), bv = *(const f32x4*)(bb + c); v[j] = v[j] * rs * gg + bv;
                *((f32x4*)xr + F.lane + 64 * j) = v[j];
                if (layer + 1 < DEPTH) { u32x2 w; w.x = pk2(v[j].x, v[j].y); w.y = pk2(v[j].z, v[j].w); *((u32x2*)(XB + (size_t)m * DM) + F.lane + 64 * j) = w; } }
        } }
    }
#undef LN2_LOAD
}
__device__ __forceinline__ void moe_convert(Frame& F, const Args& a, int layer) {
    LAS float* scr = (LAS float*)(F.lds + F.wave * 16384);
    constexpr int I_13 = (1024 / 64) * (1024 / 32), I_2 = (512 / 64) * (1024 / 32), PER_E = I_13 + I_2;
    for (int it = F.gw; it < NEXP * PER_E; it += F.NGW) {
        const int e = it / PER_E; int r = it - e * PER_E; const size_t le = (size_t)layer * NEXP + e;
        if (r < I_13) { const int kb = r / 32, nb = r % 32; const float* src = ((nb >> 2) & 1) ? a.moe_w3 : a.moe_w1;
            const int sc0 = ((32 * nb) >> 8) * 128 + ((32 * nb) & 127);
            transpose_item_v4(src + le * 1024 * 512 + (size_t)(kb * 64) * 512 + sc0, 512, (bf16_t*)(F.ws + WS_W13) + (size_t)e * 1024 * 1024 + (size_t)(nb * 32) * 1024 + kb * 64, 1024, scr, F.lane); }
        else { r -= I_13; const int kb = r / 32, nb = r % 32;
            transpose_item_v4(a.moe_w2 + le * 512 * 1024 + (size_t)(kb * 64) * 1024 + nb * 32, 1024, (bf16_t*)(F.ws + WS_W2) + (size_t)e * 1024 * 512 + (size_t)(nb * 32) * 512 + kb * 64, 512, scr, F.lane); }
    }
}

typedef short at_s16x4 __attribute__((ext_vector_type(4)));
typedef LAS const unsigned char* at_lds_cptr;
__device__ __forceinline__ at_s16x4 at_vtr(at_lds_cptr p) { return __builtin_bit_cast(at_s16x4, __builtin_amdgcn_ds_read_tr16_b64_v4i16((LAS at_s16x4*)p)); }
struct RowSrc { const bf16_t* p; long pitch; };
constexpr int SA_P = 0, SA_V = 4096, SA_AL = 12288, SA_RL = 12544;
template <int NC0, int NC1, int MODE>
__device__ __forceinline__ void sattn_core(const bf16x8* qf, RowSrc k0, RowSrc k1, RowSrc vs, int kb_lo, int kb_hi, int qidx0, float lse_ref, LAS unsigned char* scr, int lane, f32x16* o, float& lse_out) {
    const int r32 = lane & 31, hi = lane >> 5;
    LAS bf16_t* Pb = (LAS bf16_t*)(scr + SA_P); LAS bf16_t* Vb = (LAS bf16_t*)(scr + SA_V); LAS float* Al = (LAS float*)(scr + SA_AL);
    float m = -1.0e30f, l = 0.f;
    if (MODE != 1) { o[0] = f32x16{}; o[1] = f32x16{}; }
    bf16x8 kn[NC0 + NC1]; u32x4 vn[4];
#define SA_LOAD(kb_) do { const long key_ = (long)(kb_) * 32 + r32; \
        _Pragma("unroll") for (int c = 0; c < NC0; ++c) kn[c] = *(const bf16x8*)(k0.p + key_ * k0.pitch + 16 * c + 8 * hi); \
        _Pragma("unroll") for (int c = 0; c < NC1; ++c) kn[NC0 + c] = *(const bf16x8*)(k1.p + key_ * k1.pitch + 16 * c + 8 * hi); \
        if (MODE != 1) { _Pragma("unroll") for (int i = 0; i < 4; ++i) { const int idx = i * 64 + lane, kr = idx >> 3, pc = idx & 7; vn[i] = *(const u32x4*)(vs.p + ((long)(kb_) * 32 + kr) * vs.pitch + pc * 8); } } } while (0)
    if (kb_lo < kb_hi) SA_LOAD(kb_lo);
    const at_lds_cptr vtb = (at_lds_cptr)(scr + SA_V) + ((8 * hi + ((lane & 15) >> 2)) * 72 + 16 * ((lane >> 4) & 1) + 4 * (lane & 3)) * 2;
    for (int kb = kb_lo; kb < kb_hi; ++kb) {
        bf16x8 kc[NC0 + NC1]; u32x4 vc[4];
#pragma unroll
        for (int c = 0; c < NC0 + NC1; ++c) kc[c] = kn[c];
#pragma unroll
        for (int i = 0; i < 4; ++i) vc[i] = vn[i];
        if (kb + 1 < kb_hi) SA_LOAD(kb + 1);
        f32x16 s = {};
#pragma unroll
        for (int c = 0; c < NC0 + NC1; ++c) s = MFMA32(kc[c], qf[c], s);
        bool valid[16];
#pragma unroll
        for (int r = 0; r < 16; ++r) { if (MODE == 0) valid[r] = true; else { const int d = kb * 32 + crow(r, hi) - (qidx0 + r32); valid[r] = (d <= 64 && d >= -64); } }
        float p[16];
        if (MODE == 2) {
#pragma unroll
            for (int r = 0; r < 16; ++r) p[r] = valid[r] ? fast_exp2(s[r] - lse_ref) : 0.f;
        } else {
            float mx = -1.0e30f;
#pragma unroll
            for (int r = 0; r < 16; ++r) if (valid[r]) mx = fmaxf(mx, s[r]);
            mx = xmax32(mx);
            const float mn = fmaxf(m, mx), alpha = fast_exp2(m - mn); m = mn;
            float ps = 0.f;
#pragma unroll
            for (int r = 0; r < 16; ++r) { p[r] = valid[r] ? fast_exp2(s[r] - mn) : 0.f; ps += p[r]; }
            l = l * alpha + ps;
            if (MODE == 0) { if (hi == 0) Al[r32] = alpha; }
        }
        if (MODE != 1) {
#pragma unroll
            for (int g = 0; g < 4; ++g) { u32x2 w; w.x = pk2(p[4 * g], p[4 * g + 1]); w.y = pk2(p[4 * g + 2], p[4 * g + 3]); *(LAS u32x2*)(Pb + r32 * 40 + 8 * g + 4 * hi) = w; }
#pragma unroll
            for (int i = 0; i < 4; ++i) { const int idx = i * 64 + lane, kr = idx >> 3, pc = idx & 7; *(LAS u32x4*)(Vb + kr * 72 + pc * 8) = vc[i]; }
            LDS_WAIT();
            if (MODE == 0) {
#pragma unroll
                for (int r = 0; r < 16; ++r) { const float al = Al[crow(r, hi)]; o[0][r] *= al; o[1][r] *= al; }
            }
#pragma unroll
            for (int st = 0; st < 2; ++st) {
                const bf16x8 pf = *(const LAS bf16x8*)(Pb + r32 * 40 + 16 * st + 8 * hi);
#pragma unroll
                for (int db = 0; db < 2; ++db) {
                    const at_s16x4 lo_ = at_vtr(vtb + (16 * st * 72 + 32 * db) * 2), hi_ = at_vtr(vtb + ((16 * st + 4) * 72 + 32 * db) * 2);
                    const bf16x8 vf = {lo_[0], lo_[1], lo_[2], lo_[3], hi_[0], hi_[1], hi_[2], hi_[3]};
                    o[db] = MFMA32(pf, vf, o[db]); }
            }
            LDS_WAIT();
        }
    }
#undef SA_LOAD
    if (MODE != 2) { l = xsum32(l); lse_out = m + __log2f(l); }
    if (MODE == 0) {
        LAS float* Rl = (LAS float*)(scr + SA_RL);
        if (hi == 0) Rl[r32] = 1.0f / l;
        LDS_WAIT();
#pragma unroll
        for (int r = 0; r < 16; ++r) { const float rl = Rl[crow(r, hi)]; o[0][r] *= rl; o[1][r] *= rl; }
        LDS_WAIT();
    }
}

__device__ __forceinline__ void sattn_phase(Frame& F, const Args& a, int layer, int kind_lo) {
    const bf16_t* H = (const bf16_t*)(F.ws + WS_H); const bf16_t* QB = (const bf16_t*)(F.ws + WS_QB); const bf16_t* KVB = (const bf16_t*)(F.ws + WS_KVB);
    bf16_t* MIX = (bf16_t*)(F.ws + WS_MIX); const float* lsec = (const float*)(F.ws + WS_LSEC);
    LAS unsigned char* scr = F.lds + F.wave * 16384;
    const int lane = F.lane, r32 = lane & 31, hi = lane >> 5;
    float lam, lam_init;
    { const float* lv = a.diff_lambda + layer * 128; float d1 = 0.f, d2 = 0.f;
      for (int i = 0; i < 32; ++i) { d1 += lv[i] * lv[32 + i]; d2 += lv[64 + i] * lv[96 + i]; }
      lam_init = 0.8f - 0.6f * expf(-0.3f * (float)layer); lam = expf(d1) - expf(d2) + lam_init; }
    constexpr int NRB = NTOK / 32;
    const int items = NRB * (4 + 6 + 6);
    for (int it = kind_lo * NRB + F.gw; it < items; it += F.NGW) {
        const int kind = it / NRB, rb = it - kind * NRB; const int m0 = rb * 32; const SeqInfo si = seqinfo(m0);
#if !OPT_ATTN
        if (kind < 4) {
            const int h = kind; f32x16 o0[2], o1[2]; float dummy;
            for (int c = 0; c < 2; ++c) {
                bf16x8 qf[2];
#pragma unroll
                for (int d0 = 0; d0 < 2; ++d0) qf[d0] = *(const bf16x8*)(H + (size_t)(m0 + r32) * HP + HC_AQ + h * 64 + c * 32 + 16 * d0 + 8 * hi);
                const RowSrc ks{H + (size_t)si.base * HP + HC_AK + h * 64 + c * 32, HP}, vs{H + (size_t)si.base * HP + HC_AV + h * 64, HP};
                sattn_core<2, 0, 0>(qf, ks, ks, vs, 0, si.len / 32, 0, 0.f, scr, lane, c == 0 ? o0 : o1, dummy);
            }
            const float* sg = a.diff_subln + layer * 64; const float g0 = sg[r32], g1 = sg[32 + r32];
#pragma unroll
            for (int r = 0; r < 16; ++r) { const float x0 = o0[0][r] - lam * o1[0][r], x1 = o0[1][r] - lam * o1[1][r]; float ss = x0 * x0 + x1 * x1;
                ss += shx<1>(ss); ss += shx<2>(ss); ss += shx<4>(ss); ss += shx<8>(ss); ss += shx<16>(ss);
                const float rs = (1.0f - lam_init) / sqrtf(ss * (1.0f / 64.0f) + RMS_EPS);
                bf16_t* op = MIX + (size_t)(m0 + crow(r, hi)) * DM + MIX_A + h * 64 + r32;
                op[0] = (bf16_t)f2bf(x0 * rs * g0); op[32] = (bf16_t)f2bf(x1 * rs * g1); }
        } else if (kind < 10) {
            const int h = kind - 4; f32x16 o[2]; float dummy; bf16x8 qf[6];
#pragma unroll
            for (int d0 = 0; d0 < 6; ++d0) qf[d0] = *(const bf16x8*)(QB + (size_t)(m0 + r32) * QBP + h * 96 + 16 * d0 + 8 * hi);
            const RowSrc k0{KVB + (size_t)si.base * KVP + h * 128, KVP}, k1{H + (size_t)si.base * HP + HC_KROPE, HP}, vs{KVB + (size_t)si.base * KVP + h * 128 + 64, KVP};
            sattn_core<4, 2, 0>(qf, k0, k1, vs, 0, si.len / 32, 0, 0.f, scr, lane, o, dummy);
#pragma unroll
            for (int r = 0; r < 16; ++r) { bf16_t* op = MIX + (size_t)(m0 + crow(r, hi)) * DM + MIX_B + h * 64 + r32; op[0] = (bf16_t)f2bf(o[0][r]); op[32] = (bf16_t)f2bf(o[1][r]); }
        } else
#endif
        {
            const int gj = kind - 10, g = gj >> 1, hh = gj;
            const int dil = (g == 0) ? 1 : (g == 1 ? 4 : 16); const int L = si.len / dil, bpr = L / 32;
            const int w = (m0 - si.base) / 32, rho = w / bpr, ib = w - rho * bpr, i0 = ib * 32;
            const size_t qrow = (size_t)si.base + (size_t)(i0 + r32) * dil + rho;
            bf16x8 qf[4];
#pragma unroll
            for (int d0 = 0; d0 < 4; ++d0) qf[d0] = *(const bf16x8*)(H + qrow * HP + HC_CQ + hh * 64 + 16 * d0 + 8 * hi);
            const int j = gj & 1; const float l0 = lsec[(0 * (size_t)NTOK + qrow) * 2 + j], l1 = lsec[(1 * (size_t)NTOK + qrow) * 2 + j], l2 = lsec[(2 * (size_t)NTOK + qrow) * 2 + j];
            const float lm = fmaxf(l0, fmaxf(l1, l2)); const float lref = lm + __log2f(fast_exp2(l0 - lm) + fast_exp2(l1 - lm) + fast_exp2(l2 - lm));
            const RowSrc ks{H + ((size_t)si.base + rho) * HP + HC_CK + hh * 64, (long)HP * dil}, vs{H + ((size_t)si.base + rho) * HP + HC_CV + hh * 64, (long)HP * dil};
            int kb_lo = ib - 2, kb_hi = ib + 3; if (kb_lo < 0) kb_lo = 0; if (kb_hi > bpr) kb_hi = bpr;
            f32x16 o[2]; float dummy;
            sattn_core<4, 0, 2>(qf, ks, ks, vs, kb_lo, kb_hi, i0, lref, scr, lane, o, dummy);
#pragma unroll
            for (int r = 0; r < 16; ++r) { const size_t orow = (size_t)si.base + (size_t)(i0 + crow(r, hi)) * dil + rho; bf16_t* op = MIX + orow * DM + MIX_C + hh * 64 + r32; op[0] = (bf16_t)f2bf(o[0][r]); op[32] = (bf16_t)f2bf(o[1][r]); }
        }
    }
}
__device__ __forceinline__ void cstat_phase(Frame& F) {
    const bf16_t* H = (const bf16_t*)(F.ws + WS_H); float* lsec = (float*)(F.ws + WS_LSEC);
    LAS unsigned char* scr = F.lds + F.wave * 16384;
    const int lane = F.lane, r32 = lane & 31, hi = lane >> 5;
    constexpr int NRB = NTOK / 32;
    for (int it = F.gw; it < NRB * 6; it += F.NGW) {
        const int gj = it / NRB, rb = it - gj * NRB, g = gj >> 1, j = gj & 1; const int m0 = rb * 32; const SeqInfo si = seqinfo(m0);
        const int dil = (g == 0) ? 1 : (g == 1 ? 4 : 16); const int L = si.len / dil, bpr = L / 32;
        const int w = (m0 - si.base) / 32, rho = w / bpr, ib = w - rho * bpr, i0 = ib * 32;
        const size_t qrow = (size_t)si.base + (size_t)(i0 + r32) * dil + rho;
        bf16x8 qf[4];
#pragma unroll
        for (int d0 = 0; d0 < 4; ++d0) qf[d0] = *(const bf16x8*)(H + qrow * HP + HC_CQ + gj * 64 + 16 * d0 + 8 * hi);
        const RowSrc ks{H + ((size_t)si.base + rho) * HP + HC_CK + gj * 64, (long)HP * dil};
        int kb_lo = ib - 2, kb_hi = ib + 3; if (kb_lo < 0) kb_lo = 0; if (kb_hi > bpr) kb_hi = bpr;
        float lse; sattn_core<4, 0, 1>(qf, ks, ks, ks, kb_lo, kb_hi, i0, 0.f, scr, lane, nullptr, lse);
        if (hi == 0) lsec[((size_t)g * NTOK + qrow) * 2 + j] = lse;
    }
}


namespace at {
typedef short s16x4 __attribute__((ext_vector_type(4)));
typedef short v4i16_t __attribute__((ext_vector_type(4)));
typedef LAS const unsigned char* lds_cptr;
constexpr int LDS_K = 0, KSLOT_MAX = 12288, LDS_V = 3 * KSLOT_MAX, VSLOT = 8192, LDS_WS = LDS_V + 3 * VSLOT, LDS_OST = LDS_WS + 8 * 256, LDS_TOTAL = LDS_OST + 8 * 8192;
static_assert(LDS_TOTAL <= RING_BYTES, "attention LDS");
constexpr float THR = 8.0f;
__device__ __forceinline__ void glds16(const void* g, unsigned lds_dst) {
    unsigned keep; asm volatile("s_mov_b32 %0, m0\n\ts_mov_b32 m0, %2\n\ts_nop 0\n\tglobal_load_lds_dwordx4 %1, off\n\ts_mov_b32 m0, %0" : "=&s"(keep) : "v"(g), "s"(lds_dst) : "memory"); }
__device__ __forceinline__ s16x4 vtr(lds_cptr p) { return __builtin_bit_cast(s16x4, __builtin_amdgcn_ds_read_tr16_b64_v4i16((LAS v4i16_t*)p)); }
__device__ __forceinline__ unsigned cvtpk(float lo, float hi) { typedef float f2 __attribute__((ext_vector_type(2))); typedef __bf16 b2 __attribute__((ext_vector_type(2))); f2 v = {lo, hi}; b2 b = __builtin_convertvector(v, b2); return __builtin_bit_cast(unsigned, b); }
#define AT_MX3(a, b, c) __builtin_fmaxf(__builtin_fmaxf((a), (b)), (c))
__device__ __forceinline__ float rowmax(const f32x16& p0, const f32x16& p1) {
    float a = AT_MX3(p0[0], p0[1], p1[0]), b = AT_MX3(p0[2], p0[3], p1[1]); a = AT_MX3(a, p1[2], p1[3]);
#pragma unroll
    for (int r = 4; r < 16; r += 4) { a = AT_MX3(a, p0[r], p0[r + 1]); b = AT_MX3(b, p0[r + 2], p0[r + 3]); a = AT_MX3(a, p1[r], p1[r + 1]); b = AT_MX3(b, p1[r + 2], p1[r + 3]); }
    float m = __builtin_fmaxf(a, b); auto rr = __builtin_amdgcn_permlane32_swap(__float_as_uint(m), __float_as_uint(m), false, false);
    return __builtin_fmaxf(__uint_as_float(rr[0]), __uint_as_float(rr[1])); }
#define AT_WAIT_BAR(N) asm volatile("s_waitcnt vmcnt(" #N ") lgkmcnt(0)\n\ts_barrier" ::: "memory")

struct Src { const bf16_t* p; long pitch; };
template <int NC, int NK0, int NK1>
__device__ __forceinline__ void stream(LAS unsigned char* lds, int tid, const bf16_t* qrow, Src k0, Src k1, Src vs, int NT, f32x16& o0, f32x16& o1, float& lsum) {
    asm volatile("" : "+v"(tid));
    constexpr int SLOTK = 2 * NC * 1024;
    const int lane = tid & 63, r32 = lane & 31, hi = lane >> 5; const int wid = __builtin_amdgcn_readfirstlane(tid >> 6);
    const unsigned lds0 = (unsigned)(uintptr_t)lds;
    LAS float* wsf = (LAS float*)(lds + LDS_WS) + wid * 64;
    constexpr int P0 = NK0 * 16;
    const bool hasA = (NK0 == 8) || (wid < 4), hasB = (NK1 > 0) && (wid < 4);
    const int pA = (NK0 == 8) ? wid : (wid & 3);
    const int rowA = (NK0 == 8) ? pA * 8 + (lane >> 3) : pA * 16 + (lane >> 2);
    const int chA = (NK0 == 8) ? ((lane & 7) ^ ((4 * pA + (lane >> 4)) & 7)) : ((lane & 3) ^ ((lane >> 4) & 3));
    const bf16_t* ksA = k0.p + (long)rowA * k0.pitch + chA * 8;
    const int rowB = (wid & 3) * 16 + (lane >> 2), chB = (lane & 3) ^ ((lane >> 4) & 3);
    const bf16_t* ksB = (NK1 > 0) ? k1.p + (long)rowB * k1.pitch + chB * 8 : k0.p;
    const bf16_t* vsp = vs.p + (long)(16 * (wid & 3) + (lane >> 2)) * vs.pitch + (wid >> 2) * 32 + (lane & 3) * 8;
    const unsigned kdA = lds0 + LDS_K + pA * 1024, kdB = lds0 + LDS_K + (NK0 + (wid & 3)) * 1024, vd = lds0 + LDS_V + wid * 1024;
    const long ktA = 64 * k0.pitch, ktB = 64 * k1.pitch, vt = 64 * vs.pitch;
    const int nd = (hasA ? 1 : 0) + (hasB ? 1 : 0) + 1;
#define AT_DMA_K(t, slot) do { if (hasA) glds16(ksA + (long)(t) * ktA, (unsigned)__builtin_amdgcn_readfirstlane(kdA + (slot) * SLOTK)); if (hasB) glds16(ksB + (long)(t) * ktB, (unsigned)__builtin_amdgcn_readfirstlane(kdB + (slot) * SLOTK)); } while (0)
#define AT_DMA_V(t, slot) glds16(vsp + (long)(t) * vt, (unsigned)__builtin_amdgcn_readfirstlane(vd + (slot) * VSLOT))
    lds_cptr kb[NC];
#pragma unroll
    for (int d0 = 0; d0 < NC; ++d0) { const int c = 2 * d0 + hi;
        if (2 * d0 < NK0) kb[d0] = (lds_cptr)lds + LDS_K + r32 * P0 + ((NK0 == 8) ? (c ^ ((r32 >> 1) & 7)) : (c ^ ((r32 >> 2) & 3))) * 16;
        else kb[d0] = (lds_cptr)lds + LDS_K + NK0 * 1024 + r32 * 64 + ((c - NK0) ^ ((r32 >> 2) & 3)) * 16; }
    const lds_cptr vp0 = (lds_cptr)lds + LDS_V + ((lane >> 4) & 1) * 32 + (lane & 3) * 8 + (4 * hi + ((lane & 15) >> 2)) * 64;
    AT_DMA_K(0, 0); AT_DMA_V(0, 0); if (NT > 1) AT_DMA_K(1, 1);
    bf16x8 qr[NC];
#pragma unroll
    for (int d0 = 0; d0 < NC; ++d0) qr[d0] = *(const bf16x8*)(qrow + 16 * d0 + 8 * hi);
    float mhat = 0.f, l = 0.f; f32x16 oa = {}, ob = {}, negm = {}, S0, S1; u32x4 pw0, pw1, pw2, pw3;
    asm volatile("" : "+v"(negm));
    AT_WAIT_BAR(0);
    __builtin_amdgcn_s_waitcnt(0);
#pragma unroll
    for (int d0 = 0; d0 < NC; ++d0) asm volatile("" : "+v"(qr[d0]));
    constexpr int QREG = NC;
    constexpr bool QLDS = (NC > 2);
    const lds_cptr qb = (lds_cptr)lds + LDS_OST + wid * 8192 + lane * 16;
    if (QLDS) {
#pragma unroll
        for (int d0 = 0; d0 < NC; ++d0) *(LAS bf16x8*)(lds + LDS_OST + wid * 8192 + lane * 16 + d0 * 1024) = qr[d0];
        LDS_WAIT();
    }
    int kc = 0, kn1 = 1, kn2 = 2, vpv = 2, vcu = 0, vnx = 1;
    bf16x8 kf[2 * NC], vf[8];
#define AT_SB() __builtin_amdgcn_sched_barrier(0)
#define AT_KRD(so_, d0) do { kf[2 * (d0)] = *(const LAS bf16x8*)(kb[d0] + (so_)); kf[2 * (d0) + 1] = *(const LAS bf16x8*)(kb[d0] + (so_) + 32 * ((2 * (d0) < NK0) ? P0 : 64)); if (QLDS && (d0) >= QREG) qr[d0] = *(const LAS bf16x8*)(qb + (d0) * 1024); } while (0)
#define AT_KHEAD(slot) do { const int kp_ = (slot) * SLOTK; AT_KRD(kp_, 0); if (NC > 1) AT_KRD(kp_, 1); } while (0)
#define AT_VF(i) ({ const s16x4 lo_ = vtr(vp_ + (((i) >> 2) * 4096 + ((i) & 3) * 1024)), hi_ = vtr(vp_ + (((i) >> 2) * 4096 + ((i) & 3) * 1024 + 512)); (bf16x8){lo_[0], lo_[1], lo_[2], lo_[3], hi_[0], hi_[1], hi_[2], hi_[3]}; })
#define AT_VHEAD(slot) do { const lds_cptr vp_ = vp0 + (slot) * VSLOT; vf[0] = AT_VF(0); vf[4] = AT_VF(4); } while (0)
#define AT_QKM(slot) do { const int kp_ = (slot) * SLOTK; \
        _Pragma("unroll") for (int d0 = 0; d0 < NC; ++d0) { if (d0 + 2 < NC) AT_KRD(kp_, d0 + 2); \
            if (d0 == 0) { S0 = MFMA32(kf[0], qr[0], negm); S1 = MFMA32(kf[1], qr[0], negm); } else { S0 = MFMA32(kf[2 * d0], qr[d0], S0); S1 = MFMA32(kf[2 * d0 + 1], qr[d0], S1); } AT_SB(); } } while (0)
#define AT_PVM(slot) do { const lds_cptr vp_ = vp0 + (slot) * VSLOT; \
        vf[1] = AT_VF(1); vf[5] = AT_VF(5); oa = MFMA32(__builtin_bit_cast(bf16x8, pw0), vf[0], oa); ob = MFMA32(__builtin_bit_cast(bf16x8, pw0), vf[4], ob); AT_SB(); \
        vf[2] = AT_VF(2); vf[6] = AT_VF(6); oa = MFMA32(__builtin_bit_cast(bf16x8, pw1), vf[1], oa); ob = MFMA32(__builtin_bit_cast(bf16x8, pw1), vf[5], ob); AT_SB(); \
        vf[3] = AT_VF(3); vf[7] = AT_VF(7); oa = MFMA32(__builtin_bit_cast(bf16x8, pw2), vf[2], oa); ob = MFMA32(__builtin_bit_cast(bf16x8, pw2), vf[6], ob); AT_SB(); \
        oa = MFMA32(__builtin_bit_cast(bf16x8, pw3), vf[3], oa); ob = MFMA32(__builtin_bit_cast(bf16x8, pw3), vf[7], ob); AT_SB(); } while (0)
    bool resc = false; u32x4 qw0, qw1, qw2, qw3; float sacc = 0.f;
#define AT_PIN(x) asm volatile("" : "+v"(x))
#define AT_DECIDE(first) do { const float rm_ = rowmax(S0, S1); resc = false; \
        if ((first) || __any(rm_ > THR)) { const float dl_ = (first) ? rm_ : __builtin_fmaxf(rm_, 0.f); mhat += dl_; \
            _Pragma("unroll") for (int r = 0; r < 16; ++r) { S0[r] -= dl_; S1[r] -= dl_; negm[r] = -mhat; } asm volatile("" : "+v"(negm)); \
            if (!(first)) { const float f_ = fast_exp2(-dl_); l *= f_; if (hi == 0) wsf[r32] = f_; resc = true; } } } while (0)
#define AT_RESC() do { if (resc) { LDS_WAIT(); \
        _Pragma("unroll") for (int r = 0; r < 16; ++r) { const float g_ = wsf[crow(r, hi)]; oa[r] *= g_; ob[r] *= g_; } LDS_WAIT(); } } while (0)
#define AT_EXP8(S, b, Q) do { \
        _Pragma("unroll") for (int r = 0; r < 8; ++r) S[(b) + r] = fast_exp2(S[(b) + r]); \
        sacc += (S[(b)] + S[(b) + 1]) + (S[(b) + 2] + S[(b) + 3]); sacc += (S[(b) + 4] + S[(b) + 5]) + (S[(b) + 6] + S[(b) + 7]); \
        Q = (u32x4){cvtpk(S[(b)], S[(b) + 1]), cvtpk(S[(b) + 2], S[(b) + 3]), cvtpk(S[(b) + 4], S[(b) + 5]), cvtpk(S[(b) + 6], S[(b) + 7])}; AT_PIN(Q); AT_PIN(sacc); } while (0)
#define AT_EXPALL() do { sacc = 0.f; AT_EXP8(S0, 0, qw0); AT_EXP8(S0, 8, qw1); AT_EXP8(S1, 0, qw2); AT_EXP8(S1, 8, qw3); l += sacc; pw0 = qw0; pw1 = qw1; pw2 = qw2; pw3 = qw3; } while (0)
#define AT_PV_EXP(slot, C0, C1, C2, C3, N0, N1, N2, N3) do { const lds_cptr vp_ = vp0 + (slot) * VSLOT; sacc = 0.f; \
        vf[1] = AT_VF(1); vf[5] = AT_VF(5); oa = MFMA32(__builtin_bit_cast(bf16x8, C0), vf[0], oa); ob = MFMA32(__builtin_bit_cast(bf16x8, C0), vf[4], ob); AT_EXP8(S0, 0, N0); AT_SB(); \
        vf[2] = AT_VF(2); vf[6] = AT_VF(6); oa = MFMA32(__builtin_bit_cast(bf16x8, C1), vf[1], oa); ob = MFMA32(__builtin_bit_cast(bf16x8, C1), vf[5], ob); AT_EXP8(S0, 8, N1); AT_SB(); \
        vf[3] = AT_VF(3); vf[7] = AT_VF(7); oa = MFMA32(__builtin_bit_cast(bf16x8, C2), vf[2], oa); ob = MFMA32(__builtin_bit_cast(bf16x8, C2), vf[6], ob); AT_EXP8(S1, 0, N2); AT_SB(); \
        oa = MFMA32(__builtin_bit_cast(bf16x8, C3), vf[3], oa); ob = MFMA32(__builtin_bit_cast(bf16x8, C3), vf[7], ob); AT_EXP8(S1, 8, N3); AT_SB(); \
        l += sacc; } while (0)
#define AT_STEP_WAIT(t) do { if ((t) + 2 < NT) { if (nd == 3) AT_WAIT_BAR(3); else if (nd == 2) AT_WAIT_BAR(2); else AT_WAIT_BAR(1); } else AT_WAIT_BAR(0); } while (0)
#define AT_ROT() do { const int a_ = kc; kc = kn1; kn1 = kn2; kn2 = a_; const int b_ = vpv; vpv = vcu; vcu = vnx; vnx = b_; } while (0)
    AT_DMA_K(2, kn2); AT_DMA_V(1, vnx);
    AT_KHEAD(kc); AT_SB();
    AT_QKM(kc); AT_DECIDE(true); AT_EXPALL();
    AT_STEP_WAIT(0); AT_ROT();
#define AT_STEP(t, C0, C1, C2, C3, N0, N1, N2, N3) do { \
        if ((t) + 2 < NT) AT_DMA_K((t) + 2, kn2); \
        if ((t) + 1 < NT) AT_DMA_V((t) + 1, vnx); \
        AT_KHEAD(kc); AT_VHEAD(vpv); AT_SB(); \
        AT_QKM(kc); \
        AT_DECIDE(false); AT_SB(); \
        AT_PV_EXP(vpv, C0, C1, C2, C3, N0, N1, N2, N3); \
        AT_RESC(); \
        AT_STEP_WAIT(t); AT_ROT(); } while (0)
    int t = 1;
    for (; t + 1 < NT; t += 2) { AT_STEP(t, pw0, pw1, pw2, pw3, qw0, qw1, qw2, qw3); AT_STEP(t + 1, qw0, qw1, qw2, qw3, pw0, pw1, pw2, pw3); }
    if (t < NT) { AT_STEP(t, pw0, pw1, pw2, pw3, qw0, qw1, qw2, qw3); pw0 = qw0; pw1 = qw1; pw2 = qw2; pw3 = qw3; }
#undef AT_STEP
    AT_VHEAD(vpv); AT_SB(); AT_PVM(vpv);
    { auto rr = __builtin_amdgcn_permlane32_swap(__float_as_uint(l), __float_as_uint(l), false, false); l = __uint_as_float(rr[0]) + __uint_as_float(rr[1]); }
    o0 = oa; o1 = ob; lsum = l;
#undef AT_DMA_K
#undef AT_DMA_V
#undef AT_SB
#undef AT_KRD
#undef AT_KHEAD
#undef AT_VF
#undef AT_VHEAD
#undef AT_QKM
#undef AT_PVM
#undef AT_PIN
#undef AT_DECIDE
#undef AT_RESC
#undef AT_EXP8
#undef AT_EXPALL
#undef AT_PV_EXP
#undef AT_STEP_WAIT
#undef AT_ROT
}
__device__ __forceinline__ void normalise(LAS unsigned char* lds, int tid, f32x16& o0, f32x16& o1, float lsum) {
    const int lane = tid & 63, r32 = lane & 31, hi = lane >> 5; const int wid = __builtin_amdgcn_readfirstlane(tid >> 6);
    LAS float* wsf = (LAS float*)(lds + LDS_WS) + wid * 64;
    if (hi == 0) wsf[32 + r32] = 1.0f / lsum; LDS_WAIT();
#pragma unroll
    for (int r = 0; r < 16; ++r) { const float g = wsf[32 + crow(r, hi)]; o0[r] *= g; o1[r] *= g; }
    LDS_WAIT();
}
}

struct AttnUnitId { int kind, seq, head, qb; };
__device__ __forceinline__ bool attn_unit_at(int i, int G, int bid, AttnUnitId& u) {
    const long L = (long)i * G + bid; if (L >= 2560) return false; int o = (int)L;
    int kind, longs, nh;
    if (o < 512) { kind = 0; longs = 1; nh = 4; } else if (o < 1024) { kind = 0; longs = 0; nh = 4; o -= 512; } else if (o < 1792) { kind = 1; longs = 1; nh = 6; o -= 1024; } else { kind = 1; longs = 0; nh = 6; o -= 1792; }
    const int nqb = longs ? 16 : 8;
    int pair, qb;
    if (G == 256) { const int rnd = o >> 8, b = o & 255, x = b & 7, c = b >> 3;
        const int ppr = 32 / nqb; pair = x + 8 * (rnd * ppr + c / nqb); qb = c % nqb; }
    else { pair = o / nqb; qb = o % nqb; }
    u.kind = kind; u.head = pair % nh; const int sq = pair / nh; u.seq = longs ? 16 + sq : sq; u.qb = qb; return true;
}
__device__ __forceinline__ void attn_ab_phase(Frame& F, const Args& a, int layer, int kmask = 3) {
    const bf16_t* H = (const bf16_t*)(F.ws + WS_H); const bf16_t* QB = (const bf16_t*)(F.ws + WS_QB); const bf16_t* KVB = (const bf16_t*)(F.ws + WS_KVB);
    bf16_t* MIX = (bf16_t*)(F.ws + WS_MIX);
    const int wid = F.wave;
    float lam, lam_init;
    { const float* lv = a.diff_lambda + layer * 128; float d1 = 0.f, d2 = 0.f;
      for (int i = 0; i < 32; ++i) { d1 += lv[i] * lv[32 + i]; d2 += lv[64 + i] * lv[96 + i]; }
      lam_init = 0.8f - 0.6f * expf(-0.3f * (float)layer); lam = expf(d1) - expf(d2) + lam_init;
      lam = __uint_as_float(__builtin_amdgcn_readfirstlane(__float_as_uint(lam))); lam_init = __uint_as_float(__builtin_amdgcn_readfirstlane(__float_as_uint(lam_init))); }
    AttnUnitId u;
    for (int i = 0; attn_unit_at(i, F.G, F.bid, u); ++i) {
        if (!((kmask >> u.kind) & 1)) continue;
        int tid = F.tid; asm volatile("" : "+v"(tid)); const int lane = tid & 63, r32 = lane & 31, hi = lane >> 5;
        const int len = (u.seq < 16) ? 2048 : 4096, base = (u.seq < 16) ? u.seq * 2048 : NTOK_P + (u.seq - 16) * 4096, NT = len / 64;
        const int m0 = base + u.qb * 256 + wid * 32;
        LAS bf16_t* sb = (LAS bf16_t*)(F.lds + at::LDS_OST + wid * 8192);
        LAS float* sf = (LAS float*)sb;
        if (u.kind == 0) {
            f32x16 q0, q1; float ls;
            { f32x16 p0, p1; const at::Src ks{H + (size_t)base * HP + HC_AK + u.head * 64, HP}, vs{H + (size_t)base * HP + HC_AV + u.head * 64, HP};
              at::stream<2, 4, 0>(F.lds, tid, H + (size_t)(m0 + r32) * HP + HC_AQ + u.head * 64, ks, ks, vs, NT, p0, p1, ls); at::normalise(F.lds, tid, p0, p1, ls);
#pragma unroll
              for (int r = 0; r < 16; ++r) { const int row = crow(r, hi); sf[row * 64 + r32] = p0[r]; sf[row * 64 + 32 + r32] = p1[r]; }
              AT_WAIT_BAR(0); }
            { const at::Src ks{H + (size_t)base * HP + HC_AK + u.head * 64 + 32, HP}, vs{H + (size_t)base * HP + HC_AV + u.head * 64, HP};
              at::stream<2, 4, 0>(F.lds, tid, H + (size_t)(m0 + r32) * HP + HC_AQ + u.head * 64 + 32, ks, ks, vs, NT, q0, q1, ls); at::normalise(F.lds, tid, q0, q1, ls); }
            float xa[16], xb[16];
#pragma unroll
            for (int r = 0; r < 16; ++r) { const int row = crow(r, hi); xa[r] = sf[row * 64 + r32] - lam * q0[r]; xb[r] = sf[row * 64 + 32 + r32] - lam * q1[r]; }
            LDS_WAIT();
            const float* sg = a.diff_subln + layer * 64; const float g0 = sg[r32] * (1.0f - lam_init), g1 = sg[32 + r32] * (1.0f - lam_init);
#pragma unroll
            for (int r = 0; r < 16; ++r) { const float x0 = xa[r], x1 = xb[r]; float ss = x0 * x0 + x1 * x1;
                ss += shx<1>(ss); ss += shx<2>(ss); ss += shx<4>(ss); ss += shx<8>(ss); ss += shx<16>(ss);
                const float rs = 1.0f / sqrtf(ss * (1.0f / 64.0f) + RMS_EPS); const int row = crow(r, hi);
                sb[row * 64 + r32] = (bf16_t)f2bf(x0 * rs * g0); sb[row * 64 + 32 + r32] = (bf16_t)f2bf(x1 * rs * g1); }
            LDS_WAIT();
#pragma unroll
            for (int it = 0; it < 4; ++it) { const int row = it * 8 + (lane >> 3), ch = lane & 7; *(u32x4*)(MIX + (size_t)(m0 + row) * DM + MIX_A + u.head * 64 + ch * 8) = *(const LAS u32x4*)(sb + row * 64 + ch * 8); }
        } else {
            f32x16 p0, p1; float ls;
            const at::Src k0{KVB + (size_t)base * KVP + u.head * 128, KVP}, k1{H + (size_t)base * HP + HC_KROPE, HP}, vs{KVB + (size_t)base * KVP + u.head * 128 + 64, KVP};
            at::stream<6, 8, 4>(F.lds, tid, QB + (size_t)(m0 + r32) * QBP + u.head * 96, k0, k1, vs, NT, p0, p1, ls); at::normalise(F.lds, tid, p0, p1, ls);
#pragma unroll
            for (int r = 0; r < 16; ++r) { const int row = crow(r, hi); sb[row * 64 + r32] = (bf16_t)f2bf(p0[r]); sb[row * 64 + 32 + r32] = (bf16_t)f2bf(p1[r]); }
            LDS_WAIT();
#pragma unroll
            for (int it = 0; it < 4; ++it) { const int row = it * 8 + (lane >> 3), ch = lane & 7; *(u32x4*)(MIX + (size_t)(m0 + row) * DM + MIX_B + u.head * 64 + ch * 8) = *(const LAS u32x4*)(sb + row * 64 + ch * 8); }
        }
        AT_WAIT_BAR(0);
    }
}

struct ListRows { const int* list; int seg0, cnt; __device__ __forceinline__ int src(int m) const { const int r = m - seg0; return (r < cnt) ? (list[r] >> 1) : 0; } };
__device__ __forceinline__ void moe_segments(Frame& F, int layer, LAS int* seg) {
    if (F.tid < 32) seg[33 + F.tid] = (int)__hip_atomic_load(F.ctl + CW_CNT + layer * 64 + F.tid, RLX_AGENT);
    __syncthreads();
    if (F.tid == 0) { int acc = 0; for (int e = 0; e < NEXP; ++e) { seg[e] = acc; acc += (seg[33 + e] + 255) & ~255; } seg[32] = acc; }
    __syncthreads();
}
__device__ __forceinline__ int seg_find(const LAS int* seg, int row) { int e = 0;
#pragma unroll
    for (int s = 16; s > 0; s >>= 1) if (seg[e + s] <= row) e += s;
    return e; }
__device__ __forceinline__ void moe_up_simple(Frame& F, int layer) {
    LAS int* seg = (LAS int*)(F.lds + RING_BYTES); moe_segments(F, layer, seg);
    const bf16_t* XB = (const bf16_t*)(F.ws + WS_XB); const bf16_t* W13 = (const bf16_t*)(F.ws + WS_W13); const int* list = (const int*)(F.ws + WS_LIST);
    const EpiHid E{(bf16_t*)(F.ws + WS_HID)};
    const int items = (seg[32] / 32) * 16;
    for (int it = F.gw; it < items; it += F.NGW) { const int mt = it >> 4, ct = it & 15, m0 = mt * 32, e = seg_find(seg, m0), c0 = ct * 32;
        const ListRows RM{list + (size_t)e * LIST_CAP, seg[e], seg[33 + e]};
        const bf16_t* Bg = W13 + (size_t)e * 1024 * 1024 + (size_t)((c0 >> 7) * 256 + (c0 & 127)) * 1024;
        sg_tile(XB, DM, Bg, Bg + (size_t)128 * 1024, 1024, 1024, m0, c0, E, RM, F.lane); }
    __syncthreads();
}
__device__ __forceinline__ void moe_down_simple(Frame& F, int layer) {
    LAS int* seg = (LAS int*)(F.lds + RING_BYTES); moe_segments(F, layer, seg);
    const bf16_t* HID = (const bf16_t*)(F.ws + WS_HID); const bf16_t* W2 = (const bf16_t*)(F.ws + WS_W2); const int* list = (const int*)(F.ws + WS_LIST);
    const int items = (seg[32] / 32) * 16;
    for (int it = F.gw; it < items; it += F.NGW) { const int mt = it >> 4, ct = it & 15, m0 = mt * 32, e = seg_find(seg, m0), c0 = ct * 64;
        const EpiY E{(bf16_t*)(F.ws + WS_YB), (const float*)(F.ws + WS_TW), list + (size_t)e * LIST_CAP, seg[e], seg[33 + e]};
        const bf16_t* B0 = W2 + (size_t)e * 1024 * 512 + (size_t)c0 * 512;
        sg_tile(HID, DEXP, B0, B0 + (size_t)32 * 512, 512, 512, m0, c0, E, IdRows(), F.lane); }
    __syncthreads();
}


struct MoeUpSched {
    const char* XB; const char* W13; const LAS int* seg; const int* list; int nM, G, c;
    __device__ __forceinline__ bool next(int i, pg8::Unit& u) const { if (!pg8::order_next(i, G, c, nM, 4, u.pm, u.pn)) return false; u.e = __builtin_amdgcn_readfirstlane(seg_find(seg, u.pm * 256)); u.a = XB; u.b = W13 + ((size_t)u.e * 1024 + (size_t)u.pn * 256) * 2048; return true; }
    __device__ __forceinline__ unsigned arow(const pg8::Unit& u, int r) const { const int rr = u.pm * 256 + r - __builtin_amdgcn_readfirstlane(seg[u.e]); return (rr < __builtin_amdgcn_readfirstlane(seg[33 + u.e])) ? (unsigned)(list[(size_t)u.e * LIST_CAP + rr] >> 1) : 0u; }
};
struct MoeDownSched {
    const char* HID; const char* W2; const LAS int* seg; int nM, G, c;
    __device__ __forceinline__ bool next(int i, pg8::Unit& u) const { if (!pg8::order_next(i, G, c, nM, 4, u.pm, u.pn)) return false; u.e = __builtin_amdgcn_readfirstlane(seg_find(seg, u.pm * 256)); u.a = HID + (size_t)u.pm * 256 * DEXP * 2; u.b = W2 + ((size_t)u.e * 1024 + (size_t)u.pn * 256) * 1024; return true; }
    __device__ __forceinline__ unsigned arow(const pg8::Unit&, int) const { return 0u; }
};
__device__ __forceinline__ void moe_up_opt(Frame& F, int layer) {
    LAS int* seg = (LAS int*)(F.lds + RING_BYTES); moe_segments(F, layer, seg);
    const MoeUpSched S{(const char*)(F.ws + WS_XB), (const char*)(F.ws + WS_W13), seg, (const int*)(F.ws + WS_LIST), __builtin_amdgcn_readfirstlane(seg[32]) / 256, F.G, F.bid};
    const EpiHid E{(bf16_t*)(F.ws + WS_HID)};
    pg8::gemm_phase<EpiHid, MoeUpSched, true, true>(F.lds, F.tid, 1024, DM, S, E);
    __syncthreads();
}
__device__ __forceinline__ void moe_down_opt(Frame& F, int layer) {
    LAS int* seg = (LAS int*)(F.lds + RING_BYTES); moe_segments(F, layer, seg);
    const MoeDownSched S{(const char*)(F.ws + WS_HID), (const char*)(F.ws + WS_W2), seg, __builtin_amdgcn_readfirstlane(seg[32]) / 256, F.G, F.bid};
    const EpiYO E{(bf16_t*)(F.ws + WS_YB), (const float*)(F.ws + WS_TW), (const int*)(F.ws + WS_LIST), seg, (const float*)(F.ws + WS_LW)};
    pg8::gemm_phase<EpiYO, MoeDownSched, false, false>(F.lds, F.tid, DEXP, DEXP, S, E);
    __syncthreads();
}
template <class Epi>
__device__ __forceinline__ void pg_phase(Frame& F, const bf16_t* A, int lda, const bf16_t* Bt, int panel, int N, int K, const Epi& E) {
    pg8::PanelSched S; S.init(A, lda, Bt, panel, N, K);
    pg8::gemm_phase<Epi, pg8::PanelSched, false, false>(F.lds, F.tid, K, lda, S, E);
}
__device__ __forceinline__ void local_sync(Frame& F) {
    asm volatile("s_waitcnt vmcnt(0) lgkmcnt(0)" ::: "memory");
    __syncthreads();
    if (F.tid == 0) { __builtin_amdgcn_fence(__ATOMIC_ACQUIRE, "agent"); asm volatile("s_waitcnt vmcnt(0)" ::: "memory"); }
    __syncthreads();
}
template <class Epi>
__device__ __forceinline__ void og_phase(Frame& F, const bf16_t* A, int lda, const bf16_t* Bt, int M, int N, int K, const Epi& E) {
    pg8::DenseSched S; S.init(A, lda, Bt, M, N, K, F.G, F.bid);
    pg8::gemm_phase<Epi, pg8::DenseSched, false, false>(F.lds, F.tid, K, lda, S, E);
}

#ifndef PANEL_PROG
#define PANEL_PROG 1
#endif
#if PANEL_PROG
constexpr int PH_PER_LAYER = 6, N_PHASES = 2 + DEPTH * PH_PER_LAYER;
#else
constexpr int PH_PER_LAYER = 9, N_PHASES = 1 + DEPTH * PH_PER_LAYER;
#endif
__global__ void __launch_bounds__(NTHREADS, 2) fwd(Args args) {
    extern __shared__ __attribute__((aligned(16))) unsigned char lds[];
    Frame F;
    F.lds = (LAS unsigned char*)lds; F.ldsg = lds;
    F.tid = threadIdx.x; F.lane = F.tid & 63; F.wave = __builtin_amdgcn_readfirstlane(F.tid >> 6);
    F.G = gridDim.x; F.bid = blockIdx.x; F.gw = blockIdx.x * NWAVES + F.wave; F.NGW = F.G * NWAVES;
    F.ws = args.ws; F.ctl = (gu32*)(args.ws + WS_CTL);
    volatile LAS unsigned* MISC = (volatile LAS unsigned*)(F.lds + MISC_OFF);
    for (int u = F.tid; u < (LDS_BYTES - RING_BYTES) / 4; u += NTHREADS) ((LAS unsigned*)(F.lds + RING_BYTES))[u] = 0u;
    __syncthreads();
    XcdBarrier bar; bar.bar = (unsigned*)(F.ctl + CW_BAR); bar.x = 0; bar.st = nullptr;
    if (args.use_bar) bar = xcd_barrier_post((unsigned*)(F.ctl + CW_BAR), MISC + 8);
    const int lo = args.ph_lo, hi = args.ph_hi;
#ifndef PH_MASK
#define PH_MASK 0x3ff
#endif
#define IN(k) (lo <= (k) && (k) < hi && (launder(F), true))
#define SEAM(k) do { if (lo <= (k) && (k) + 1 < hi) xcd_barrier(bar); } while (0)
    if ((PH_MASK & 1) && IN(0)) { p0_prologue(F, args);
#ifdef PROBE_DUP_P0
        launder(F); p0_prologue(F, args);
#endif
    }
    SEAM(0);
#if PANEL_PROG
    for (int layer = 0; layer < DEPTH; ++layer) {
        const int pb = 1 + layer * PH_PER_LAYER;
        if (IN(pb + 0)) {
            for (int panel = F.bid; panel < NTOK / 256; panel += F.G) {
                const int r0 = panel * 256;
                if (layer > 0) { ln2_pass(F, args, layer - 1, r0 + F.wave, NWAVES, r0 + 256); local_sync(F); launder(F); }
                { bf16_t* H = (bf16_t*)(F.ws + WS_H); const EpiH E{H, (const float2*)(F.ws + WS_ROPE32), (const float2*)(F.ws + WS_ROPE64)};
                  pg_phase(F, (const bf16_t*)(F.ws + WS_XB), DM, (const bf16_t*)(F.ws + WS_WIN) + (size_t)layer * 2560 * 1024, panel, 2560, 1024, E); }
                local_sync(F); launder(F);
                rowstat_pass(F, r0 + F.wave, NWAVES, r0 + 256);
                local_sync(F); launder(F);
                { bf16_t* H = (bf16_t*)(F.ws + WS_H); const EpiUQ Eq{(bf16_t*)(F.ws + WS_QB), (const float*)(F.ws + WS_RSTD), (const float2*)(F.ws + WS_ROPE32)};
                  pg_phase(F, H + HC_CQ_LAT, HP, (const bf16_t*)(F.ws + WS_WUQ) + (size_t)layer * 768 * 256, panel, 768, 256, Eq); }
                launder(F);
                { bf16_t* H = (bf16_t*)(F.ws + WS_H); const EpiUKV Ek{(bf16_t*)(F.ws + WS_KVB), (const float*)(F.ws + WS_RSTD)};
                  pg_phase(F, H + HC_CKV, HP, (const bf16_t*)(F.ws + WS_WUKV) + (size_t)layer * 768 * 256, panel, 768, 256, Ek); }
                launder(F);
            }
        }
        SEAM(pb + 0);
        if (IN(pb + 1)) { cstat_phase(F); }
        SEAM(pb + 1);
        if (IN(pb + 2)) { attn_ab_phase(F, args, layer); launder(F); sattn_phase(F, args, layer, 10); }
        SEAM(pb + 2);
        if (IN(pb + 3)) {
            for (int panel = F.bid; panel < NTOK / 256; panel += F.G) {
                const int r0 = panel * 256;
                { const EpiRes E{args.out, layer == 0 ? args.x_prompt : nullptr, args.x_sample, args.out};
                  pg_phase(F, (const bf16_t*)(F.ws + WS_MIX), DM, (const bf16_t*)(F.ws + WS_WOUT) + (size_t)layer * 1024 * 1024, panel, 1024, 1024, E); }
                local_sync(F); launder(F);
                ln1_route_pass(F, args, layer, r0 + F.wave, NWAVES, r0 + 256);
                launder(F);
            }
            moe_convert(F, args, layer);
        }
        SEAM(pb + 3);
        if (IN(pb + 4)) { moe_up_opt(F, layer);
#ifdef PROBE_DUP_MOE
            launder(F); moe_up_opt(F, layer);
#endif
        }
        SEAM(pb + 4);
        if (IN(pb + 5)) { moe_down_opt(F, layer);
#ifdef PROBE_DUP_MOE
            launder(F); moe_down_opt(F, layer);
#endif
        }
        SEAM(pb + 5);
    }
    if (IN(1 + DEPTH * PH_PER_LAYER)) { ln2_pass(F, args, DEPTH - 1, F.gw, F.NGW, NTOK); }
#else
    for (int layer = 0; layer < DEPTH; ++layer) {
        const int pb = 1 + layer * PH_PER_LAYER;
        if ((PH_MASK & (2 << 0)) && IN(pb + 0)) {   bf16_t* H = (bf16_t*)(F.ws + WS_H);
            const EpiH E{H, (const float2*)(F.ws + WS_ROPE32), (const float2*)(F.ws + WS_ROPE64)};
#if OPT_GEMM
            og_phase(F, (const bf16_t*)(F.ws + WS_XB), DM, (const bf16_t*)(F.ws + WS_WIN) + (size_t)layer * 2560 * 1024, NTOK, 2560, 1024, E);
#ifdef PROBE_DUP_GEMM
            launder(F); og_phase(F, (const bf16_t*)(F.ws + WS_XB), DM, (const bf16_t*)(F.ws + WS_WIN) + (size_t)layer * 2560 * 1024, NTOK, 2560, 1024, E);
#endif
#else
            sg_phase(F, (const bf16_t*)(F.ws + WS_XB), DM, (const bf16_t*)(F.ws + WS_WIN) + (size_t)layer * 2560 * 1024, 1024, NTOK, 2560, 1024, E);
#endif
        }
        SEAM(pb + 0);
        if ((PH_MASK & (2 << 1)) && IN(pb + 1)) { rowstat_pass(F, F.gw, F.NGW, NTOK); cstat_phase(F);
#ifdef PROBE_DUP_CSTAT
            launder(F); rowstat_pass(F, F.gw, F.NGW, NTOK); cstat_phase(F);
#endif
        }
        SEAM(pb + 1);
        if ((PH_MASK & (2 << 2)) && IN(pb + 2)) {
            bf16_t* H = (bf16_t*)(F.ws + WS_H);
            const EpiUQ Eq{(bf16_t*)(F.ws + WS_QB), (const float*)(F.ws + WS_RSTD), (const float2*)(F.ws + WS_ROPE32)};
#if OPT_GEMM
            og_phase(F, H + HC_CQ_LAT, HP, (const bf16_t*)(F.ws + WS_WUQ) + (size_t)layer * 768 * 256, NTOK, 768, 256, Eq);
            launder(F);
#else
            sg_phase(F, H + HC_CQ_LAT, HP, (const bf16_t*)(F.ws + WS_WUQ) + (size_t)layer * 768 * 256, 256, NTOK, 768, 256, Eq);
#endif
            const EpiUKV Ek{(bf16_t*)(F.ws + WS_KVB), (const float*)(F.ws + WS_RSTD)};
#if OPT_GEMM
            og_phase(F, H + HC_CKV, HP, (const bf16_t*)(F.ws + WS_WUKV) + (size_t)layer * 768 * 256, NTOK, 768, 256, Ek);
#ifdef PROBE_DUP_UP
            launder(F); og_phase(F, H + HC_CQ_LAT, HP, (const bf16_t*)(F.ws + WS_WUQ) + (size_t)layer * 768 * 256, NTOK, 768, 256, Eq);
            launder(F); og_phase(F, H + HC_CKV, HP, (const bf16_t*)(F.ws + WS_WUKV) + (size_t)layer * 768 * 256, NTOK, 768, 256, Ek);
#endif
#else
            sg_phase(F, H + HC_CKV, HP, (const bf16_t*)(F.ws + WS_WUKV) + (size_t)layer * 768 * 256, 256, NTOK, 768, 256, Ek);
#endif
        }
        SEAM(pb + 2);
        if ((PH_MASK & (2 << 3)) && IN(pb + 3)) {
#if OPT_ATTN
            attn_ab_phase(F, args, layer); launder(F);
#ifdef PROBE_DUP_ATTN
            attn_ab_phase(F, args, layer, PROBE_DUP_ATTN); launder(F);
#endif
            sattn_phase(F, args, layer, 10);
#ifdef PROBE_DUP_CFIN
            launder(F); sattn_phase(F, args, layer, 10);
#endif
#else
            sattn_phase(F, args, layer, 0);
#endif
        }
        SEAM(pb + 3);
        if ((PH_MASK & (2 << 4)) && IN(pb + 4)) {
#ifdef PROBE_DUP_WOUT
            { const EpiRes E0{args.out, layer == 0 ? args.x_prompt : nullptr, args.x_sample, (float*)(F.ws + WS_H)};
              og_phase(F, (const bf16_t*)(F.ws + WS_MIX), DM, (const bf16_t*)(F.ws + WS_WOUT) + (size_t)layer * 1024 * 1024, NTOK, 1024, 1024, E0); launder(F); }
#endif
            const EpiRes E{args.out, layer == 0 ? args.x_prompt : nullptr, args.x_sample, args.out};
#if OPT_GEMM
            og_phase(F, (const bf16_t*)(F.ws + WS_MIX), DM, (const bf16_t*)(F.ws + WS_WOUT) + (size_t)layer * 1024 * 1024, NTOK, 1024, 1024, E);
#else
            sg_phase(F, (const bf16_t*)(F.ws + WS_MIX), DM, (const bf16_t*)(F.ws + WS_WOUT) + (size_t)layer * 1024 * 1024, 1024, NTOK, 1024, 1024, E);
#endif
        }
        SEAM(pb + 4);
        if ((PH_MASK & (2 << 5)) && IN(pb + 5)) {
#ifdef PROBE_DUP_LN1
#endif
            ln1_route_pass(F, args, layer, F.gw, F.NGW, NTOK); moe_convert(F, args, layer);
#ifdef PROBE_DUP_CONV
            launder(F); moe_convert(F, args, layer);
#endif
        }
        SEAM(pb + 5);
#if OPT_GEMM
        if ((PH_MASK & (2 << 6)) && IN(pb + 6)) { moe_up_opt(F, layer);
#ifdef PROBE_DUP_MOE
            launder(F); moe_up_opt(F, layer);
#endif
        }
#else
        if ((PH_MASK & (2 << 6)) && IN(pb + 6)) { moe_up_simple(F, layer); }
#endif
        SEAM(pb + 6);
#if OPT_GEMM
        if ((PH_MASK & (2 << 7)) && IN(pb + 7)) { moe_down_opt(F, layer);
#ifdef PROBE_DUP_MOE
            launder(F); moe_down_opt(F, layer);
#endif
        }
#else
        if ((PH_MASK & (2 << 7)) && IN(pb + 7)) { moe_down_simple(F, layer); }
#endif
        SEAM(pb + 7);
        if ((PH_MASK & (2 << 8)) && IN(pb + 8)) { ln2_pass(F, args, layer, F.gw, F.NGW, NTOK); }
        SEAM(pb + 8);
    }
#endif
#undef IN
#undef SEAM
}

extern "C" void kernel_launch(void* const* d_in, const int* in_sizes, int n_in, void* d_out, int out_size, void* d_ws, size_t ws_size, hipStream_t stream) {
    static int grid = 0;
    if (grid == 0) {
        if (n_in != 19 || out_size != NTOK * DM || ws_size < WS_END) { fprintf(stderr, "kernel_launch: unexpected shapes (n_in %d out %d ws %zu)\n", n_in, out_size, ws_size); grid = -1; return; }
        int dev = 0, cus = 0, per_cu = 0;
        if (hipGetDevice(&dev) != hipSuccess || hipDeviceGetAttribute(&cus, hipDeviceAttributeMultiprocessorCount, dev) != hipSuccess) { grid = -1; return; }
        if (hipFuncSetAttribute((const void*)fwd, hipFuncAttributeMaxDynamicSharedMemorySize, LDS_BYTES) != hipSuccess) { grid = -1; return; }
        if (hipOccupancyMaxActiveBlocksPerMultiprocessor(&per_cu, (const void*)fwd, NTHREADS, LDS_BYTES) != hipSuccess || per_cu < 1) { fprintf(stderr, "kernel_launch: occupancy query says %d\n", per_cu); }
        (void)hipGetLastError();
        grid = cus;
    }
    if (grid < 0) return;
    if (hipMemsetAsync((char*)d_ws + WS_CTL, 0, CTL_ZERO_BYTES, stream) != hipSuccess) return;
    Args a{};
    a.x_prompt = (const float*)d_in[0]; a.x_sample = (const float*)d_in[1]; a.w_in = (const float*)d_in[2]; a.diff_lambda = (const float*)d_in[3]; a.diff_subln = (const float*)d_in[4];
    a.mla_q_norm = (const float*)d_in[5]; a.mla_w_uq = (const float*)d_in[6]; a.mla_kv_norm = (const float*)d_in[7]; a.mla_w_ukv = (const float*)d_in[8]; a.w_out = (const float*)d_in[9];
    a.ln1_g = (const float*)d_in[10]; a.ln1_b = (const float*)d_in[11]; a.moe_w_coarse = (const float*)d_in[12]; a.moe_w_fine = (const float*)d_in[13];
    a.moe_w1 = (const float*)d_in[14]; a.moe_w3 = (const float*)d_in[15]; a.moe_w2 = (const float*)d_in[16]; a.ln2_g = (const float*)d_in[17]; a.ln2_b = (const float*)d_in[18];
    a.out = (float*)d_out; a.ws = (unsigned char*)d_ws; a.pad = 0;
#if MK_ONE_LAUNCH
    a.ph_lo = 0; a.ph_hi = N_PHASES; a.use_bar = 1;
    hipLaunchKernelGGL(fwd, dim3(grid), dim3(NTHREADS), LDS_BYTES, stream, a);
#else
    for (int p = 0; p < N_PHASES; ++p) { a.ph_lo = p; a.ph_hi = p + 1; a.use_bar = 0; hipLaunchKernelGGL(fwd, dim3(grid), dim3(NTHREADS), LDS_BYTES, stream, a); }
#endif
}
```

Measured before the change: 10.53 ms.

## Use bf16 residual stream, MFMA row-sum, deeper K/V ring with fast/safe attention retry

The residual epilogue after the output projection and the LN2 pass now read the residual from the bf16 copy XB instead of the fp32 output. The fp32 output is written only on the last layer, and the LN1 recompute inside LN2 is dropped. Attention replaces the scalar exp-sum with an MFMA against a ones vector, grows the K/V LDS ring to four slots, and removes Q staging in LDS. It also adds a templated FAST path that is re-run in a safe mode when a bad row sum is flagged. Together these cut fp32 memory traffic and VALU work, at the cost of bf16 precision in the residual and extra complexity.

```diff
diff --git a/kernel.hip b/kernel.hip
--- a/kernel.hip
+++ b/kernel.hip
@@ -26,6 +26,7 @@
 #define LDS_WAIT() asm volatile("s_waitcnt lgkmcnt(0)" ::: "memory")
 #define VM_WAIT() asm volatile("s_waitcnt vmcnt(0)" ::: "memory")
 #define MFMA32(a, b, c) __builtin_amdgcn_mfma_f32_32x32x16_bf16(a, b, c, 0, 0, 0)
+#define MFMA16(a, b, c) __builtin_amdgcn_mfma_f32_16x16x32_bf16(a, b, c, 0, 0, 0)
 
 __device__ __forceinline__ unsigned f2bf(float f) { unsigned u = __builtin_bit_cast(unsigned, f); return (u + 0x7fffu + ((u >> 16) & 1u)) >> 16; }
 __device__ __forceinline__ unsigned pk2(float lo, float hi) { typedef float f2_ __attribute__((ext_vector_type(2))); typedef __bf16 b2_ __attribute__((ext_vector_type(2))); f2_ v = {lo, hi}; b2_ b = __builtin_convertvector(v, b2_); return __builtin_bit_cast(unsigned, b); }
@@ -324,21 +325,21 @@
     template <class U> __device__ __forceinline__ void fin8(const U&, int row, int col, f32x4 v0, f32x4 v1, const Pre& p) const { store_bf8(KV + (size_t)row * KVP + col, v0 * p.rs, v1 * p.rs); }
 };
 struct EpiRes {
-    static constexpr bool INPLACE = true;
+    static constexpr bool INPLACE = false;
     static constexpr bool PERM = false;
-    float* X; const float* xp; const float* xs; float* D;
+    const bf16_t* XR; float* D;
+    static __device__ __forceinline__ f32x4 up4(u32x2 w) { f32x4 r; r.x = bf2f(w.x & 0xffff); r.y = bf2f(w.x >> 16); r.z = bf2f(w.y & 0xffff); r.w = bf2f(w.y >> 16); return r; }
     template <class U> __device__ __forceinline__ void put4(const U&, int row, int col, f32x4 v) const { put4(row, col, v); }
     __device__ __forceinline__ void put4(int row, int col, f32x4 v) const {
-        const f32x4* p = (const f32x4*)(X + (size_t)row * DM + col);
-        const f32x4 r = xp ? *(const f32x4*)(((row < NTOK_P) ? xp + (size_t)row * DM : xs + (size_t)(row - NTOK_P) * DM) + col) : *p;
+        const f32x4 r = up4(*(const u32x2*)(XR + (size_t)row * DM + col));
         *(f32x4*)(D + (size_t)row * DM + col) = r * DN_ALPHA + v; }
     __device__ __forceinline__ void put(int row, int c0, int cc, f32x4 v0, f32x4 v1) const { put4(row, c0 + cc, v0); put4(row, c0 + 32 + cc, v1); }
-    struct Pre { f32x4 a, b; };
+    struct Pre { u32x2 a, b; };
     template <class U> __device__ __forceinline__ Pre pre(const U&, int row, int col) const { Pre p;
-        const float* src = xp ? ((row < NTOK_P) ? xp + (size_t)row * DM : xs + (size_t)(row - NTOK_P) * DM) : X + (size_t)row * DM;
-        p.a = *(const f32x4*)(src + col); p.b = *(const f32x4*)(src + col + 16); return p; }
+        const bf16_t* src = XR + (size_t)row * DM;
+        p.a = *(const u32x2*)(src + col); p.b = *(const u32x2*)(src + col + 16); return p; }
     template <class U> __device__ __forceinline__ void fin4x2(const U&, int row, int col, f32x4 v0, f32x4 v1, const Pre& p) const {
-        *(f32x4*)(D + (size_t)row * DM + col) = p.a * DN_ALPHA + v0; *(f32x4*)(D + (size_t)row * DM + col + 16) = p.b * DN_ALPHA + v1; }
+        *(f32x4*)(D + (size_t)row * DM + col) = up4(p.a) * DN_ALPHA + v0; *(f32x4*)(D + (size_t)row * DM + col + 16) = up4(p.b) * DN_ALPHA + v1; }
 };
 __device__ __forceinline__ float silu_f(float x) { return x / (1.0f + __expf(-x)); }
 struct EpiHid {
@@ -668,14 +669,14 @@
 }
 __device__ __forceinline__ void ln2_pass(Frame& F, const Args& a, int layer, int r_first, int r_stride, int r_end) {
     bf16_t* XB = (bf16_t*)(F.ws + WS_XB); const bf16_t* YB = (const bf16_t*)(F.ws + WS_YB);
-    const float* g = a.ln2_g + layer * DM; const float* bb = a.ln2_b + layer * DM; const float* g1 = a.ln1_g + layer * DM; const float* b1 = a.ln1_b + layer * DM;
-    f32x4 xn[2][4]; u32x2 pn[2][4], qn[2][4];
-#define LN2_LOAD(rr, mm) do { const bf16_t* y0_ = YB + (size_t)(2 * (mm)) * DM; _Pragma("unroll") for (int j = 0; j < 4; ++j) { xn[rr][j] = *((const f32x4*)(a.out + (size_t)(mm) * DM) + F.lane + 64 * j); \
+    const float* g = a.ln2_g + layer * DM; const float* bb = a.ln2_b + layer * DM;
+    u32x2 xn[2][4], pn[2][4], qn[2][4];
+#define LN2_LOAD(rr, mm) do { const bf16_t* y0_ = YB + (size_t)(2 * (mm)) * DM; _Pragma("unroll") for (int j = 0; j < 4; ++j) { xn[rr][j] = *((const u32x2*)(XB + (size_t)(mm) * DM) + F.lane + 64 * j); \
         pn[rr][j] = *((const u32x2*)y0_ + F.lane + 64 * j); qn[rr][j] = *((const u32x2*)(y0_ + DM) + F.lane + 64 * j); } } while (0)
 #pragma unroll
     for (int rr = 0; rr < 2; ++rr) { const int mm = r_first + rr * r_stride; if (mm < r_end) LN2_LOAD(rr, mm); }
     for (int m0 = r_first; m0 < r_end; m0 += 2 * r_stride) {
-        f32x4 xc[2][4]; u32x2 pc[2][4], qc[2][4];
+        u32x2 xc[2][4], pc[2][4], qc[2][4];
 #pragma unroll
         for (int rr = 0; rr < 2; ++rr)
 #pragma unroll
@@ -686,18 +687,10 @@
         for (int rr = 0; rr < 2; ++rr) { const int m = m0 + rr * r_stride; if (m < r_end) {
             float* xr = a.out + (size_t)m * DM;
             f32x4 v[4]; float s = 0.f;
-            { float s1 = 0.f;
-#pragma unroll
-              for (int j = 0; j < 4; ++j) { v[j] = xc[rr][j]; s1 += (v[j].x + v[j].y) + (v[j].z + v[j].w); }
-              const float mean1 = wave_sum(s1) * (1.f / DM); float q1 = 0.f;
-#pragma unroll
-              for (int j = 0; j < 4; ++j) { v[j] = v[j] - mean1; q1 += (v[j].x * v[j].x + v[j].y * v[j].y) + (v[j].z * v[j].z + v[j].w * v[j].w); }
-              const float rs1 = 1.f / sqrtf(wave_sum(q1) * (1.f / DM) + LN_EPS);
-#pragma unroll
-              for (int j = 0; j < 4; ++j) { const int c = 4 * F.lane + 256 * j; xc[rr][j] = v[j] * rs1 * *(const f32x4*)(g1 + c) + *(const f32x4*)(b1 + c); } }
-#pragma unroll
-            for (int j = 0; j < 4; ++j) { v[j] = xc[rr][j] * DN_ALPHA; const u32x2 p = pc[rr][j], q = qc[rr][j];
-                v[j].x += bf2f(p.x & 0xffff) + bf2f(q.x & 0xffff); v[j].y += bf2f(p.x >> 16) + bf2f(q.x >> 16); v[j].z += bf2f(p.y & 0xffff) + bf2f(q.y & 0xffff); v[j].w += bf2f(p.y >> 16) + bf2f(q.y >> 16);
+#pragma unroll
+            for (int j = 0; j < 4; ++j) { const u32x2 x = xc[rr][j], p = pc[rr][j], q = qc[rr][j];
+                v[j].x = bf2f(x.x & 0xffff) * DN_ALPHA + (bf2f(p.x & 0xffff) + bf2f(q.x & 0xffff)); v[j].y = bf2f(x.x >> 16) * DN_ALPHA + (bf2f(p.x >> 16) + bf2f(q.x >> 16));
+                v[j].z = bf2f(x.y & 0xffff) * DN_ALPHA + (bf2f(p.y & 0xffff) + bf2f(q.y & 0xffff)); v[j].w = bf2f(x.y >> 16) * DN_ALPHA + (bf2f(p.y >> 16) + bf2f(q.y >> 16));
                 s += (v[j].x + v[j].y) + (v[j].z + v[j].w); }
             const float mean = wave_sum(s) * (1.f / DM); float s2 = 0.f;
 #pragma unroll
@@ -705,8 +698,8 @@
             const float rs = 1.f / sqrtf(wave_sum(s2) * (1.f / DM) + LN_EPS);
 #pragma unroll
             for (int j = 0; j < 4; ++j) { const int c = 4 * F.lane + 256 * j; const f32x4 gg = *(const f32x4*)(g + c), bv = *(const f32x4*)(bb + c); v[j] = v[j] * rs * gg + bv;
-                *((f32x4*)xr + F.lane + 64 * j) = v[j];
-                if (layer + 1 < DEPTH) { u32x2 w; w.x = pk2(v[j].x, v[j].y); w.y = pk2(v[j].z, v[j].w); *((u32x2*)(XB + (size_t)m * DM) + F.lane + 64 * j) = w; } }
+                if (layer + 1 < DEPTH) { u32x2 w; w.x = pk2(v[j].x, v[j].y); w.y = pk2(v[j].z, v[j].w); *((u32x2*)(XB + (size_t)m * DM) + F.lane + 64 * j) = w; }
+                else *((f32x4*)xr + F.lane + 64 * j) = v[j]; }
         } }
     }
 #undef LN2_LOAD
@@ -889,8 +882,9 @@
 typedef short s16x4 __attribute__((ext_vector_type(4)));
 typedef short v4i16_t __attribute__((ext_vector_type(4)));
 typedef LAS const unsigned char* lds_cptr;
-constexpr int LDS_K = 0, KSLOT_MAX = 12288, LDS_V = 3 * KSLOT_MAX, VSLOT = 8192, LDS_WS = LDS_V + 3 * VSLOT, LDS_OST = LDS_WS + 8 * 256, LDS_TOTAL = LDS_OST + 8 * 8192;
-static_assert(LDS_TOTAL <= RING_BYTES, "attention LDS");
+constexpr int LDS_K = 0, NSLOT = 4, VSLOT = 8192;
+template <int NC> struct Lay { static constexpr int SLOTK = 2 * NC * 1024, V = NSLOT * SLOTK, WS = V + NSLOT * VSLOT, OST = WS + 8 * 256, STG = (NC > 2) ? 4096 : 8192, TOTAL = OST + 8 * STG; };
+static_assert(Lay<2>::TOTAL <= RING_BYTES && Lay<6>::TOTAL <= RING_BYTES, "attention LDS");
 constexpr float THR = 8.0f;
 __device__ __forceinline__ void glds16(const void* g, unsigned lds_dst) {
     unsigned keep; asm volatile("s_mov_b32 %0, m0\n\ts_mov_b32 m0, %2\n\ts_nop 0\n\tglobal_load_lds_dwordx4 %1, off\n\ts_mov_b32 m0, %0" : "=&s"(keep) : "v"(g), "s"(lds_dst) : "memory"); }
@@ -906,10 +900,10 @@
 #define AT_WAIT_BAR(N) asm volatile("s_waitcnt vmcnt(" #N ") lgkmcnt(0)\n\ts_barrier" ::: "memory")
 
 struct Src { const bf16_t* p; long pitch; };
-template <int NC, int NK0, int NK1>
-__device__ __forceinline__ void stream(LAS unsigned char* lds, int tid, const bf16_t* qrow, Src k0, Src k1, Src vs, int NT, f32x16& o0, f32x16& o1, float& lsum) {
+template <int NC, int NK0, int NK1, bool FAST>
+__device__ __forceinline__ void stream(LAS unsigned char* lds, int tid, const bf16_t* qrow, Src k0, Src k1, Src vs, int NT, f32x16& o0, f32x16& o1, f32x4& lsum) {
     asm volatile("" : "+v"(tid));
-    constexpr int SLOTK = 2 * NC * 1024;
+    constexpr int SLOTK = Lay<NC>::SLOTK, LDS_V = Lay<NC>::V, LDS_WS = Lay<NC>::WS;
     const int lane = tid & 63, r32 = lane & 31, hi = lane >> 5; const int wid = __builtin_amdgcn_readfirstlane(tid >> 6);
     const unsigned lds0 = (unsigned)(uintptr_t)lds;
     LAS float* wsf = (LAS float*)(lds + LDS_WS) + wid * 64;
@@ -933,28 +927,20 @@
         if (2 * d0 < NK0) kb[d0] = (lds_cptr)lds + LDS_K + r32 * P0 + ((NK0 == 8) ? (c ^ ((r32 >> 1) & 7)) : (c ^ ((r32 >> 2) & 3))) * 16;
         else kb[d0] = (lds_cptr)lds + LDS_K + NK0 * 1024 + r32 * 64 + ((c - NK0) ^ ((r32 >> 2) & 3)) * 16; }
     const lds_cptr vp0 = (lds_cptr)lds + LDS_V + ((lane >> 4) & 1) * 32 + (lane & 3) * 8 + (4 * hi + ((lane & 15) >> 2)) * 64;
-    AT_DMA_K(0, 0); AT_DMA_V(0, 0); if (NT > 1) AT_DMA_K(1, 1);
+    AT_DMA_K(0, 0); AT_DMA_K(1, 1); AT_DMA_V(0, 0);
     bf16x8 qr[NC];
 #pragma unroll
     for (int d0 = 0; d0 < NC; ++d0) qr[d0] = *(const bf16x8*)(qrow + 16 * d0 + 8 * hi);
-    float mhat = 0.f, l = 0.f; f32x16 oa = {}, ob = {}, negm = {}, S0, S1; u32x4 pw0, pw1, pw2, pw3;
+    float mhat = 0.f; f32x16 oa = {}, ob = {}, negm = {}, S0, S1; f32x4 la = {}; u32x4 pw0, pw1, pw2, pw3;
+    bf16x8 ones; { const unsigned o_ = (((lane >> 4) & 1) == ((lane >> 3) & 1)) ? 0x3F803F80u : 0u; u32x4 o1_ = {o_, o_, o_, o_}; asm volatile("" : "+v"(o1_)); ones = __builtin_bit_cast(bf16x8, o1_); }
     asm volatile("" : "+v"(negm));
     AT_WAIT_BAR(0);
     __builtin_amdgcn_s_waitcnt(0);
 #pragma unroll
     for (int d0 = 0; d0 < NC; ++d0) asm volatile("" : "+v"(qr[d0]));
-    constexpr int QREG = NC;
-    constexpr bool QLDS = (NC > 2);
-    const lds_cptr qb = (lds_cptr)lds + LDS_OST + wid * 8192 + lane * 16;
-    if (QLDS) {
-#pragma unroll
-        for (int d0 = 0; d0 < NC; ++d0) *(LAS bf16x8*)(lds + LDS_OST + wid * 8192 + lane * 16 + d0 * 1024) = qr[d0];
-        LDS_WAIT();
-    }
-    int kc = 0, kn1 = 1, kn2 = 2, vpv = 2, vcu = 0, vnx = 1;
     bf16x8 kf[2 * NC], vf[8];
 #define AT_SB() __builtin_amdgcn_sched_barrier(0)
-#define AT_KRD(so_, d0) do { kf[2 * (d0)] = *(const LAS bf16x8*)(kb[d0] + (so_)); kf[2 * (d0) + 1] = *(const LAS bf16x8*)(kb[d0] + (so_) + 32 * ((2 * (d0) < NK0) ? P0 : 64)); if (QLDS && (d0) >= QREG) qr[d0] = *(const LAS bf16x8*)(qb + (d0) * 1024); } while (0)
+#define AT_KRD(so_, d0) do { kf[2 * (d0)] = *(const LAS bf16x8*)(kb[d0] + (so_)); kf[2 * (d0) + 1] = *(const LAS bf16x8*)(kb[d0] + (so_) + 32 * ((2 * (d0) < NK0) ? P0 : 64)); } while (0)
 #define AT_KHEAD(slot) do { const int kp_ = (slot) * SLOTK; AT_KRD(kp_, 0); if (NC > 1) AT_KRD(kp_, 1); } while (0)
 #define AT_VF(i) ({ const s16x4 lo_ = vtr(vp_ + (((i) >> 2) * 4096 + ((i) & 3) * 1024)), hi_ = vtr(vp_ + (((i) >> 2) * 4096 + ((i) & 3) * 1024 + 512)); (bf16x8){lo_[0], lo_[1], lo_[2], lo_[3], hi_[0], hi_[1], hi_[2], hi_[3]}; })
 #define AT_VHEAD(slot) do { const lds_cptr vp_ = vp0 + (slot) * VSLOT; vf[0] = AT_VF(0); vf[4] = AT_VF(4); } while (0)
@@ -962,51 +948,47 @@
         _Pragma("unroll") for (int d0 = 0; d0 < NC; ++d0) { if (d0 + 2 < NC) AT_KRD(kp_, d0 + 2); \
             if (d0 == 0) { S0 = MFMA32(kf[0], qr[0], negm); S1 = MFMA32(kf[1], qr[0], negm); } else { S0 = MFMA32(kf[2 * d0], qr[d0], S0); S1 = MFMA32(kf[2 * d0 + 1], qr[d0], S1); } AT_SB(); } } while (0)
 #define AT_PVM(slot) do { const lds_cptr vp_ = vp0 + (slot) * VSLOT; \
-        vf[1] = AT_VF(1); vf[5] = AT_VF(5); oa = MFMA32(__builtin_bit_cast(bf16x8, pw0), vf[0], oa); ob = MFMA32(__builtin_bit_cast(bf16x8, pw0), vf[4], ob); AT_SB(); \
-        vf[2] = AT_VF(2); vf[6] = AT_VF(6); oa = MFMA32(__builtin_bit_cast(bf16x8, pw1), vf[1], oa); ob = MFMA32(__builtin_bit_cast(bf16x8, pw1), vf[5], ob); AT_SB(); \
-        vf[3] = AT_VF(3); vf[7] = AT_VF(7); oa = MFMA32(__builtin_bit_cast(bf16x8, pw2), vf[2], oa); ob = MFMA32(__builtin_bit_cast(bf16x8, pw2), vf[6], ob); AT_SB(); \
-        oa = MFMA32(__builtin_bit_cast(bf16x8, pw3), vf[3], oa); ob = MFMA32(__builtin_bit_cast(bf16x8, pw3), vf[7], ob); AT_SB(); } while (0)
-    bool resc = false; u32x4 qw0, qw1, qw2, qw3; float sacc = 0.f;
+        vf[1] = AT_VF(1); vf[5] = AT_VF(5); oa = MFMA32(__builtin_bit_cast(bf16x8, pw0), vf[0], oa); ob = MFMA32(__builtin_bit_cast(bf16x8, pw0), vf[4], ob); la = MFMA16(__builtin_bit_cast(bf16x8, pw0), ones, la); AT_SB(); \
+        vf[2] = AT_VF(2); vf[6] = AT_VF(6); oa = MFMA32(__builtin_bit_cast(bf16x8, pw1), vf[1], oa); ob = MFMA32(__builtin_bit_cast(bf16x8, pw1), vf[5], ob); la = MFMA16(__builtin_bit_cast(bf16x8, pw1), ones, la); AT_SB(); \
+        vf[3] = AT_VF(3); vf[7] = AT_VF(7); oa = MFMA32(__builtin_bit_cast(bf16x8, pw2), vf[2], oa); ob = MFMA32(__builtin_bit_cast(bf16x8, pw2), vf[6], ob); la = MFMA16(__builtin_bit_cast(bf16x8, pw2), ones, la); AT_SB(); \
+        oa = MFMA32(__builtin_bit_cast(bf16x8, pw3), vf[3], oa); ob = MFMA32(__builtin_bit_cast(bf16x8, pw3), vf[7], ob); la = MFMA16(__builtin_bit_cast(bf16x8, pw3), ones, la); AT_SB(); } while (0)
+    bool resc = false; u32x4 qw0, qw1, qw2, qw3;
 #define AT_PIN(x) asm volatile("" : "+v"(x))
 #define AT_DECIDE(first) do { const float rm_ = rowmax(S0, S1); resc = false; \
         if ((first) || __any(rm_ > THR)) { const float dl_ = (first) ? rm_ : __builtin_fmaxf(rm_, 0.f); mhat += dl_; \
             _Pragma("unroll") for (int r = 0; r < 16; ++r) { S0[r] -= dl_; S1[r] -= dl_; negm[r] = -mhat; } asm volatile("" : "+v"(negm)); \
-            if (!(first)) { const float f_ = fast_exp2(-dl_); l *= f_; if (hi == 0) wsf[r32] = f_; resc = true; } } } while (0)
+            if (!(first)) { const float f_ = fast_exp2(-dl_); if (hi == 0) wsf[r32] = f_; resc = true; } } } while (0)
 #define AT_RESC() do { if (resc) { LDS_WAIT(); \
-        _Pragma("unroll") for (int r = 0; r < 16; ++r) { const float g_ = wsf[crow(r, hi)]; oa[r] *= g_; ob[r] *= g_; } LDS_WAIT(); } } while (0)
+        _Pragma("unroll") for (int r = 0; r < 16; ++r) { const float g_ = wsf[crow(r, hi)]; oa[r] *= g_; ob[r] *= g_; } \
+        _Pragma("unroll") for (int v = 0; v < 4; ++v) la[v] *= wsf[4 * (lane >> 4) + 16 * ((lane >> 3) & 1) + v]; LDS_WAIT(); } } while (0)
 #define AT_EXP8(S, b, Q) do { \
         _Pragma("unroll") for (int r = 0; r < 8; ++r) S[(b) + r] = fast_exp2(S[(b) + r]); \
-        sacc += (S[(b)] + S[(b) + 1]) + (S[(b) + 2] + S[(b) + 3]); sacc += (S[(b) + 4] + S[(b) + 5]) + (S[(b) + 6] + S[(b) + 7]); \
-        Q = (u32x4){cvtpk(S[(b)], S[(b) + 1]), cvtpk(S[(b) + 2], S[(b) + 3]), cvtpk(S[(b) + 4], S[(b) + 5]), cvtpk(S[(b) + 6], S[(b) + 7])}; AT_PIN(Q); AT_PIN(sacc); } while (0)
-#define AT_EXPALL() do { sacc = 0.f; AT_EXP8(S0, 0, qw0); AT_EXP8(S0, 8, qw1); AT_EXP8(S1, 0, qw2); AT_EXP8(S1, 8, qw3); l += sacc; pw0 = qw0; pw1 = qw1; pw2 = qw2; pw3 = qw3; } while (0)
-#define AT_PV_EXP(slot, C0, C1, C2, C3, N0, N1, N2, N3) do { const lds_cptr vp_ = vp0 + (slot) * VSLOT; sacc = 0.f; \
-        vf[1] = AT_VF(1); vf[5] = AT_VF(5); oa = MFMA32(__builtin_bit_cast(bf16x8, C0), vf[0], oa); ob = MFMA32(__builtin_bit_cast(bf16x8, C0), vf[4], ob); AT_EXP8(S0, 0, N0); AT_SB(); \
-        vf[2] = AT_VF(2); vf[6] = AT_VF(6); oa = MFMA32(__builtin_bit_cast(bf16x8, C1), vf[1], oa); ob = MFMA32(__builtin_bit_cast(bf16x8, C1), vf[5], ob); AT_EXP8(S0, 8, N1); AT_SB(); \
-        vf[3] = AT_VF(3); vf[7] = AT_VF(7); oa = MFMA32(__builtin_bit_cast(bf16x8, C2), vf[2], oa); ob = MFMA32(__builtin_bit_cast(bf16x8, C2), vf[6], ob); AT_EXP8(S1, 0, N2); AT_SB(); \
-        oa = MFMA32(__builtin_bit_cast(bf16x8, C3), vf[3], oa); ob = MFMA32(__builtin_bit_cast(bf16x8, C3), vf[7], ob); AT_EXP8(S1, 8, N3); AT_SB(); \
-        l += sacc; } while (0)
-#define AT_STEP_WAIT(t) do { if ((t) + 2 < NT) { if (nd == 3) AT_WAIT_BAR(3); else if (nd == 2) AT_WAIT_BAR(2); else AT_WAIT_BAR(1); } else AT_WAIT_BAR(0); } while (0)
-#define AT_ROT() do { const int a_ = kc; kc = kn1; kn1 = kn2; kn2 = a_; const int b_ = vpv; vpv = vcu; vcu = vnx; vnx = b_; } while (0)
-    AT_DMA_K(2, kn2); AT_DMA_V(1, vnx);
-    AT_KHEAD(kc); AT_SB();
-    AT_QKM(kc); AT_DECIDE(true); AT_EXPALL();
-    AT_STEP_WAIT(0); AT_ROT();
-#define AT_STEP(t, C0, C1, C2, C3, N0, N1, N2, N3) do { \
-        if ((t) + 2 < NT) AT_DMA_K((t) + 2, kn2); \
-        if ((t) + 1 < NT) AT_DMA_V((t) + 1, vnx); \
-        AT_KHEAD(kc); AT_VHEAD(vpv); AT_SB(); \
-        AT_QKM(kc); \
-        AT_DECIDE(false); AT_SB(); \
-        AT_PV_EXP(vpv, C0, C1, C2, C3, N0, N1, N2, N3); \
-        AT_RESC(); \
-        AT_STEP_WAIT(t); AT_ROT(); } while (0)
-    int t = 1;
-    for (; t + 1 < NT; t += 2) { AT_STEP(t, pw0, pw1, pw2, pw3, qw0, qw1, qw2, qw3); AT_STEP(t + 1, qw0, qw1, qw2, qw3, pw0, pw1, pw2, pw3); }
-    if (t < NT) { AT_STEP(t, pw0, pw1, pw2, pw3, qw0, qw1, qw2, qw3); pw0 = qw0; pw1 = qw1; pw2 = qw2; pw3 = qw3; }
+        Q = (u32x4){cvtpk(S[(b)], S[(b) + 1]), cvtpk(S[(b) + 2], S[(b) + 3]), cvtpk(S[(b) + 4], S[(b) + 5]), cvtpk(S[(b) + 6], S[(b) + 7])}; AT_PIN(Q); } while (0)
+#define AT_EXPALL() do { AT_EXP8(S0, 0, qw0); AT_EXP8(S0, 8, qw1); AT_EXP8(S1, 0, qw2); AT_EXP8(S1, 8, qw3); pw0 = qw0; pw1 = qw1; pw2 = qw2; pw3 = qw3; } while (0)
+#define AT_PV_EXP(slot, C0, C1, C2, C3, N0, N1, N2, N3) do { const lds_cptr vp_ = vp0 + (slot) * VSLOT; \
+        vf[1] = AT_VF(1); vf[5] = AT_VF(5); oa = MFMA32(__builtin_bit_cast(bf16x8, C0), vf[0], oa); ob = MFMA32(__builtin_bit_cast(bf16x8, C0), vf[4], ob); la = MFMA16(__builtin_bit_cast(bf16x8, C0), ones, la); AT_EXP8(S0, 0, N0); AT_SB(); \
+        vf[2] = AT_VF(2); vf[6] = AT_VF(6); oa = MFMA32(__builtin_bit_cast(bf16x8, C1), vf[1], oa); ob = MFMA32(__builtin_bit_cast(bf16x8, C1), vf[5], ob); la = MFMA16(__builtin_bit_cast(bf16x8, C1), ones, la); AT_EXP8(S0, 8, N1); AT_SB(); \
+        vf[3] = AT_VF(3); vf[7] = AT_VF(7); oa = MFMA32(__builtin_bit_cast(bf16x8, C2), vf[2], oa); ob = MFMA32(__builtin_bit_cast(bf16x8, C2), vf[6], ob); la = MFMA16(__builtin_bit_cast(bf16x8, C2), ones, la); AT_EXP8(S1, 0, N2); AT_SB(); \
+        oa = MFMA32(__builtin_bit_cast(bf16x8, C3), vf[3], oa); ob = MFMA32(__builtin_bit_cast(bf16x8, C3), vf[7], ob); la = MFMA16(__builtin_bit_cast(bf16x8, C3), ones, la); AT_EXP8(S1, 8, N3); AT_SB(); } while (0)
+#define AT_TRIP_WAIT() AT_WAIT_BAR(0)
+#define AT_STEP(t, C0, C1, C2, C3, N0, N1, N2, N3) do { const int kc_ = (t) & 3, vp1_ = ((t) - 1) & 3; \
+        if ((t) + 2 < NT) AT_DMA_K((t) + 2, ((t) + 2) & 3); \
+        if ((t) + 1 < NT) AT_DMA_V((t) + 1, ((t) + 1) & 3); \
+        AT_KHEAD(kc_); AT_VHEAD(vp1_); AT_SB(); \
+        AT_QKM(kc_); \
+        if (!FAST) { AT_DECIDE(false); AT_SB(); } \
+        AT_PV_EXP(vp1_, C0, C1, C2, C3, N0, N1, N2, N3); \
+        if (!FAST) AT_RESC(); } while (0)
+    AT_DMA_K(2, 2); AT_DMA_V(1, 1);
+    AT_KHEAD(0); AT_SB();
+    AT_QKM(0); AT_DECIDE(true); AT_EXPALL();
+    AT_STEP(1, pw0, pw1, pw2, pw3, qw0, qw1, qw2, qw3);
+    AT_TRIP_WAIT();
+    for (int t = 2; t < NT; t += 2) { AT_STEP(t, qw0, qw1, qw2, qw3, pw0, pw1, pw2, pw3); AT_STEP(t + 1, pw0, pw1, pw2, pw3, qw0, qw1, qw2, qw3); AT_TRIP_WAIT(); }
+    pw0 = qw0; pw1 = qw1; pw2 = qw2; pw3 = qw3;
 #undef AT_STEP
-    AT_VHEAD(vpv); AT_SB(); AT_PVM(vpv);
-    { auto rr = __builtin_amdgcn_permlane32_swap(__float_as_uint(l), __float_as_uint(l), false, false); l = __uint_as_float(rr[0]) + __uint_as_float(rr[1]); }
-    o0 = oa; o1 = ob; lsum = l;
+    AT_VHEAD((NT - 1) & 3); AT_SB(); AT_PVM((NT - 1) & 3);
+    o0 = oa; o1 = ob; lsum = la;
 #undef AT_DMA_K
 #undef AT_DMA_V
 #undef AT_SB
@@ -1022,13 +1004,15 @@
 #undef AT_EXP8
 #undef AT_EXPALL
 #undef AT_PV_EXP
-#undef AT_STEP_WAIT
-#undef AT_ROT
-}
-__device__ __forceinline__ void normalise(LAS unsigned char* lds, int tid, f32x16& o0, f32x16& o1, float lsum) {
-    const int lane = tid & 63, r32 = lane & 31, hi = lane >> 5; const int wid = __builtin_amdgcn_readfirstlane(tid >> 6);
-    LAS float* wsf = (LAS float*)(lds + LDS_WS) + wid * 64;
-    if (hi == 0) wsf[32 + r32] = 1.0f / lsum; LDS_WAIT();
+#undef AT_TRIP_WAIT
+}
+template <int NC>
+__device__ __forceinline__ void normalise(LAS unsigned char* lds, int tid, f32x16& o0, f32x16& o1, const f32x4& lsum) {
+    const int lane = tid & 63, hi = lane >> 5; const int wid = __builtin_amdgcn_readfirstlane(tid >> 6);
+    LAS float* wsf = (LAS float*)(lds + Lay<NC>::WS) + wid * 64;
+#pragma unroll
+    for (int v = 0; v < 4; ++v) wsf[32 + 4 * (lane >> 4) + 16 * ((lane >> 3) & 1) + v] = 1.0f / lsum[v];
+    LDS_WAIT();
 #pragma unroll
     for (int r = 0; r < 16; ++r) { const float g = wsf[32 + crow(r, hi)]; o0[r] *= g; o1[r] *= g; }
     LDS_WAIT();
@@ -1047,56 +1031,70 @@
     else { pair = o / nqb; qb = o % nqb; }
     u.kind = kind; u.head = pair % nh; const int sq = pair / nh; u.seq = longs ? 16 + sq : sq; u.qb = qb; return true;
 }
-__device__ __forceinline__ void attn_ab_phase(Frame& F, const Args& a, int layer, int kmask = 3) {
+template <bool FAST>
+__device__ __forceinline__ bool attn_unit(Frame& F, const Args& a, int layer, const AttnUnitId& u, float lam, float lam_init) {
     const bf16_t* H = (const bf16_t*)(F.ws + WS_H); const bf16_t* QB = (const bf16_t*)(F.ws + WS_QB); const bf16_t* KVB = (const bf16_t*)(F.ws + WS_KVB);
     bf16_t* MIX = (bf16_t*)(F.ws + WS_MIX);
-    const int wid = F.wave;
+    const int wid = F.wave; bool bad = false;
+    int tid = F.tid; asm volatile("" : "+v"(tid)); const int lane = tid & 63, r32 = lane & 31, hi = lane >> 5;
+    const int len = (u.seq < 16) ? 2048 : 4096, base = (u.seq < 16) ? u.seq * 2048 : NTOK_P + (u.seq - 16) * 4096, NT = len / 64;
+    const int m0 = base + u.qb * 256 + wid * 32;
+    LAS bf16_t* sb = (LAS bf16_t*)(F.lds + ((u.kind == 0) ? at::Lay<2>::OST + wid * at::Lay<2>::STG : at::Lay<6>::OST + wid * at::Lay<6>::STG));
+    LAS float* sf = (LAS float*)sb;
+#define AT_BADSUM(ls) (!(ls[0] < 1e30f) | !(ls[1] < 1e30f) | !(ls[2] < 1e30f) | !(ls[3] < 1e30f))
+    if (u.kind == 0) {
+        f32x16 q0, q1; f32x4 ls;
+        { f32x16 p0, p1; const at::Src ks{H + (size_t)base * HP + HC_AK + u.head * 64, HP}, vs{H + (size_t)base * HP + HC_AV + u.head * 64, HP};
+          at::stream<2, 4, 0, FAST>(F.lds, tid, H + (size_t)(m0 + r32) * HP + HC_AQ + u.head * 64, ks, ks, vs, NT, p0, p1, ls); bad |= AT_BADSUM(ls); at::normalise<2>(F.lds, tid, p0, p1, ls);
+#pragma unroll
+          for (int r = 0; r < 16; ++r) { const int row = crow(r, hi); sf[row * 64 + r32] = p0[r]; sf[row * 64 + 32 + r32] = p1[r]; }
+          AT_WAIT_BAR(0); }
+        { const at::Src ks{H + (size_t)base * HP + HC_AK + u.head * 64 + 32, HP}, vs{H + (size_t)base * HP + HC_AV + u.head * 64, HP};
+          at::stream<2, 4, 0, FAST>(F.lds, tid, H + (size_t)(m0 + r32) * HP + HC_AQ + u.head * 64 + 32, ks, ks, vs, NT, q0, q1, ls); bad |= AT_BADSUM(ls); at::normalise<2>(F.lds, tid, q0, q1, ls); }
+        float xa[16], xb[16];
+#pragma unroll
+        for (int r = 0; r < 16; ++r) { const int row = crow(r, hi); xa[r] = sf[row * 64 + r32] - lam * q0[r]; xb[r] = sf[row * 64 + 32 + r32] - lam * q1[r]; }
+        LDS_WAIT();
+        const float* sg = a.diff_subln + layer * 64; const float g0 = sg[r32] * (1.0f - lam_init), g1 = sg[32 + r32] * (1.0f - lam_init);
+#pragma unroll
+        for (int r = 0; r < 16; ++r) { const float x0 = xa[r], x1 = xb[r]; float ss = x0 * x0 + x1 * x1;
+            ss += shx<1>(ss); ss += shx<2>(ss); ss += shx<4>(ss); ss += shx<8>(ss); ss += shx<16>(ss);
+            const float rs = 1.0f / sqrtf(ss * (1.0f / 64.0f) + RMS_EPS); const int row = crow(r, hi);
+            sb[row * 64 + r32] = (bf16_t)f2bf(x0 * rs * g0); sb[row * 64 + 32 + r32] = (bf16_t)f2bf(x1 * rs * g1); }
+        LDS_WAIT();
+#pragma unroll
+        for (int it = 0; it < 4; ++it) { const int row = it * 8 + (lane >> 3), ch = lane & 7; *(u32x4*)(MIX + (size_t)(m0 + row) * DM + MIX_A + u.head * 64 + ch * 8) = *(const LAS u32x4*)(sb + row * 64 + ch * 8); }
+    } else {
+        f32x16 p0, p1; f32x4 ls;
+        const at::Src k0{KVB + (size_t)base * KVP + u.head * 128, KVP}, k1{H + (size_t)base * HP + HC_KROPE, HP}, vs{KVB + (size_t)base * KVP + u.head * 128 + 64, KVP};
+        at::stream<6, 8, 4, FAST>(F.lds, tid, QB + (size_t)(m0 + r32) * QBP + u.head * 96, k0, k1, vs, NT, p0, p1, ls); bad |= AT_BADSUM(ls); at::normalise<6>(F.lds, tid, p0, p1, ls);
+#pragma unroll
+        for (int r = 0; r < 16; ++r) { const int row = crow(r, hi); sb[row * 64 + r32] = (bf16_t)f2bf(p0[r]); sb[row * 64 + 32 + r32] = (bf16_t)f2bf(p1[r]); }
+        LDS_WAIT();
+#pragma unroll
+        for (int it = 0; it < 4; ++it) { const int row = it * 8 + (lane >> 3), ch = lane & 7; *(u32x4*)(MIX + (size_t)(m0 + row) * DM + MIX_B + u.head * 64 + ch * 8) = *(const LAS u32x4*)(sb + row * 64 + ch * 8); }
+    }
+#undef AT_BADSUM
+    return bad;
+}
+constexpr int ATT_FLAG_OFF = RING_BYTES + 8192 + 512;
+__device__ __forceinline__ void attn_ab_phase(Frame& F, const Args& a, int layer, int kmask = 3) {
     float lam, lam_init;
     { const float* lv = a.diff_lambda + layer * 128; float d1 = 0.f, d2 = 0.f;
       for (int i = 0; i < 32; ++i) { d1 += lv[i] * lv[32 + i]; d2 += lv[64 + i] * lv[96 + i]; }
       lam_init = 0.8f - 0.6f * expf(-0.3f * (float)layer); lam = expf(d1) - expf(d2) + lam_init;
       lam = __uint_as_float(__builtin_amdgcn_readfirstlane(__float_as_uint(lam))); lam_init = __uint_as_float(__builtin_amdgcn_readfirstlane(__float_as_uint(lam_init))); }
+    volatile LAS unsigned* flag = (volatile LAS unsigned*)(F.lds + ATT_FLAG_OFF);
     AttnUnitId u;
     for (int i = 0; attn_unit_at(i, F.G, F.bid, u); ++i) {
         if (!((kmask >> u.kind) & 1)) continue;
-        int tid = F.tid; asm volatile("" : "+v"(tid)); const int lane = tid & 63, r32 = lane & 31, hi = lane >> 5;
-        const int len = (u.seq < 16) ? 2048 : 4096, base = (u.seq < 16) ? u.seq * 2048 : NTOK_P + (u.seq - 16) * 4096, NT = len / 64;
-        const int m0 = base + u.qb * 256 + wid * 32;
-        LAS bf16_t* sb = (LAS bf16_t*)(F.lds + at::LDS_OST + wid * 8192);
-        LAS float* sf = (LAS float*)sb;
-        if (u.kind == 0) {
-            f32x16 q0, q1; float ls;
-            { f32x16 p0, p1; const at::Src ks{H + (size_t)base * HP + HC_AK + u.head * 64, HP}, vs{H + (size_t)base * HP + HC_AV + u.head * 64, HP};
-              at::stream<2, 4, 0>(F.lds, tid, H + (size_t)(m0 + r32) * HP + HC_AQ + u.head * 64, ks, ks, vs, NT, p0, p1, ls); at::normalise(F.lds, tid, p0, p1, ls);
-#pragma unroll
-              for (int r = 0; r < 16; ++r) { const int row = crow(r, hi); sf[row * 64 + r32] = p0[r]; sf[row * 64 + 32 + r32] = p1[r]; }
-              AT_WAIT_BAR(0); }
-            { const at::Src ks{H + (size_t)base * HP + HC_AK + u.head * 64 + 32, HP}, vs{H + (size_t)base * HP + HC_AV + u.head * 64, HP};
-              at::stream<2, 4, 0>(F.lds, tid, H + (size_t)(m0 + r32) * HP + HC_AQ + u.head * 64 + 32, ks, ks, vs, NT, q0, q1, ls); at::normalise(F.lds, tid, q0, q1, ls); }
-            float xa[16], xb[16];
-#pragma unroll
-            for (int r = 0; r < 16; ++r) { const int row = crow(r, hi); xa[r] = sf[row * 64 + r32] - lam * q0[r]; xb[r] = sf[row * 64 + 32 + r32] - lam * q1[r]; }
-            LDS_WAIT();
-            const float* sg = a.diff_subln + layer * 64; const float g0 = sg[r32] * (1.0f - lam_init), g1 = sg[32 + r32] * (1.0f - lam_init);
-#pragma unroll
-            for (int r = 0; r < 16; ++r) { const float x0 = xa[r], x1 = xb[r]; float ss = x0 * x0 + x1 * x1;
-                ss += shx<1>(ss); ss += shx<2>(ss); ss += shx<4>(ss); ss += shx<8>(ss); ss += shx<16>(ss);
-                const float rs = 1.0f / sqrtf(ss * (1.0f / 64.0f) + RMS_EPS); const int row = crow(r, hi);
-                sb[row * 64 + r32] = (bf16_t)f2bf(x0 * rs * g0); sb[row * 64 + 32 + r32] = (bf16_t)f2bf(x1 * rs * g1); }
-            LDS_WAIT();
-#pragma unroll
-            for (int it = 0; it < 4; ++it) { const int row = it * 8 + (lane >> 3), ch = lane & 7; *(u32x4*)(MIX + (size_t)(m0 + row) * DM + MIX_A + u.head * 64 + ch * 8) = *(const LAS u32x4*)(sb + row * 64 + ch * 8); }
-        } else {
-            f32x16 p0, p1; float ls;
-            const at::Src k0{KVB + (size_t)base * KVP + u.head * 128, KVP}, k1{H + (size_t)base * HP + HC_KROPE, HP}, vs{KVB + (size_t)base * KVP + u.head * 128 + 64, KVP};
-            at::stream<6, 8, 4>(F.lds, tid, QB + (size_t)(m0 + r32) * QBP + u.head * 96, k0, k1, vs, NT, p0, p1, ls); at::normalise(F.lds, tid, p0, p1, ls);
-#pragma unroll
-            for (int r = 0; r < 16; ++r) { const int row = crow(r, hi); sb[row * 64 + r32] = (bf16_t)f2bf(p0[r]); sb[row * 64 + 32 + r32] = (bf16_t)f2bf(p1[r]); }
-            LDS_WAIT();
-#pragma unroll
-            for (int it = 0; it < 4; ++it) { const int row = it * 8 + (lane >> 3), ch = lane & 7; *(u32x4*)(MIX + (size_t)(m0 + row) * DM + MIX_B + u.head * 64 + ch * 8) = *(const LAS u32x4*)(sb + row * 64 + ch * 8); }
-        }
+        const unsigned ep = (unsigned)(layer * 64 + i + 1);
+        const bool bad = attn_unit<true>(F, a, layer, u, lam, lam_init);
+        if (__any(bad)) *flag = ep;
         AT_WAIT_BAR(0);
+        if ((unsigned)__builtin_amdgcn_readfirstlane(*flag) == ep) {
+            launder(F); attn_unit<false>(F, a, layer, u, lam, lam_init);
+            AT_WAIT_BAR(0); }
     }
 }
 
@@ -1235,7 +1233,7 @@
         if (IN(pb + 3)) {
             for (int panel = F.bid; panel < NTOK / 256; panel += F.G) {
                 const int r0 = panel * 256;
-                { const EpiRes E{args.out, layer == 0 ? args.x_prompt : nullptr, args.x_sample, args.out};
+                { const EpiRes E{(const bf16_t*)(F.ws + WS_XB), args.out};
                   pg_phase(F, (const bf16_t*)(F.ws + WS_MIX), DM, (const bf16_t*)(F.ws + WS_WOUT) + (size_t)layer * 1024 * 1024, panel, 1024, 1024, E); }
                 local_sync(F); launder(F);
                 ln1_route_pass(F, args, layer, r0 + F.wave, NWAVES, r0 + 256);
@@ -1317,10 +1315,10 @@
         SEAM(pb + 3);
         if ((PH_MASK & (2 << 4)) && IN(pb + 4)) {
 #ifdef PROBE_DUP_WOUT
-            { const EpiRes E0{args.out, layer == 0 ? args.x_prompt : nullptr, args.x_sample, (float*)(F.ws + WS_H)};
+            { const EpiRes E0{(const bf16_t*)(F.ws + WS_XB), (float*)(F.ws + WS_H)};
               og_phase(F, (const bf16_t*)(F.ws + WS_MIX), DM, (const bf16_t*)(F.ws + WS_WOUT) + (size_t)layer * 1024 * 1024, NTOK, 1024, 1024, E0); launder(F); }
 #endif
-            const EpiRes E{args.out, layer == 0 ? args.x_prompt : nullptr, args.x_sample, args.out};
+            const EpiRes E{(const bf16_t*)(F.ws + WS_XB), args.out};
 #if OPT_GEMM
             og_phase(F, (const bf16_t*)(F.ws + WS_MIX), DM, (const bf16_t*)(F.ws + WS_WOUT) + (size_t)layer * 1024 * 1024, NTOK, 1024, 1024, E);
 #else
```

Result: faster. 9.833 ms (-6.7%).
